# Optimization experiments

Measured on AMD Instinct MI355X. Metric: run time of the kernel, lower is better.

The kernel has to match this reference:

```python
"""Streaming hybrid encoder trunk: one inference step for two request groups sharing weights.

Layer i uses token mixer (i mod 3): 0 = Hawk/Griffin recurrent block (width-4 causal
depthwise conv + RG-LRU, GeLU gate branch), 1 = chunk-banded sliding-window GQA (own chunk
+ 2 previous chunks) with learned per-head attention sinks and the shared T5 relative bias,
2 = FoX forgetting attention (per-frame causal, cumulative log-forget bias). Every layer is
post-normalised with DeepNorm: x <- LN(ALPHA*x + mixer(x)); x <- LN(ALPHA*x + sqrelu_mlp(x)).

Inputs:
  x_prompt (BATCH, SEQ, D_MODEL), x_sample (DEC_BATCH, DEC_SEQ, D_MODEL)
  state_rg_conv  (N_RG, DEC_BATCH, CONV_WIDTH-1, LRU_WIDTH)
  state_rg_h     (N_RG, DEC_BATCH, LRU_WIDTH)
  cache_swa_k/v  (N_SWA, DEC_BATCH, min(WINDOW, PAST_LEN), SWA_KV_HEADS, HEAD_DIM)
  cache_fox_k/v  (N_FOX, DEC_BATCH, PAST_LEN, N_HEADS, HEAD_DIM)
  cache_fox_logf (N_FOX, DEC_BATCH, PAST_LEN, N_HEADS)
  followed by the weights.
Returns the tuple
  (y_prompt (BATCH,SEQ,D), y_sample (DEC_BATCH,DEC_SEQ,D),
   rg_conv_p (N_RG,BATCH,3,LRU_WIDTH), rg_conv_s (N_RG,DEC_BATCH,3,LRU_WIDTH),
   rg_h_p (N_RG,BATCH,LRU_WIDTH), rg_h_s (N_RG,DEC_BATCH,LRU_WIDTH),
   swa_k_p (N_SWA,BATCH,WINDOW,KVH,HD), swa_k_s (N_SWA,DEC_BATCH,WINDOW,KVH,HD),
   swa_v_p, swa_v_s (same shapes as the k entries),
   fox_k_p (N_FOX,BATCH,SEQ,H,HD), fox_k_s (N_FOX,DEC_BATCH,DEC_SEQ,H,HD),
   fox_v_p, fox_v_s (same shapes as the k entries),
   fox_logf_p (N_FOX,BATCH,SEQ,H), fox_logf_s (N_FOX,DEC_BATCH,DEC_SEQ,H)).
"""
import math
import jax, jax.numpy as jnp
from jax import lax

D_MODEL = 1024
BATCH = 4
SEQ = 4096
DEPTH = 4
DEC_BATCH = 16
DEC_SEQ = 64
PAST_LEN = 1024

CHUNK = 64
N_MIXERS = 3
N_RG = (DEPTH + 2) // 3
N_SWA = (DEPTH + 1) // 3
N_FOX = DEPTH // 3
D_FF = 4 * D_MODEL
HEAD_DIM = 64
N_HEADS = D_MODEL // HEAD_DIM
SWA_KV_HEADS = 4
SWA_GROUP = N_HEADS // SWA_KV_HEADS
WINDOW = 128
WIN_CHUNKS = WINDOW // CHUNK
FOX_Q_BLOCK = 128
LRU_WIDTH = D_MODEL
LRU_BLOCKS = 4
LRU_BLOCK_W = LRU_WIDTH // LRU_BLOCKS
CONV_WIDTH = 4
LRU_C = 8.0
N_BUCKETS = 32
MAX_DISTANCE = 128
ALPHA = (2.0 * DEPTH) ** 0.25
BETA = (8.0 * DEPTH) ** -0.25
LN_EPS = 1e-5
ATTN_SCALE = HEAD_DIM ** -0.5


def layer_norm(x, g, b):
    xf = x.astype(jnp.float32)
    mu = jnp.mean(xf, axis=-1, keepdims=True)
    var = jnp.mean(jnp.square(xf - mu), axis=-1, keepdims=True)
    return ((xf - mu) * lax.rsqrt(var + LN_EPS) * g.astype(jnp.float32) + b.astype(jnp.float32)).astype(x.dtype)


def sq_relu_mlp(x, w_up, w_down):
    return jnp.square(jax.nn.relu(x @ w_up)) @ w_down


def _linear_combine(e1, e2):
    a1, b1 = e1
    a2, b2 = e2
    return a1 * a2, a2 * b1 + b2


def rglru_mixer(x, conv_buf, h0, w_in, conv_w, conv_b, gate_w, gate_b, lam, w_out):
    B, T, _ = x.shape
    gate, u = jnp.split(x @ w_in, 2, axis=-1)
    u_pad = jnp.concatenate([conv_buf.astype(u.dtype), u], axis=1)
    conv = conv_b + u_pad[:, 0:T] * conv_w[0]
    for k in range(1, CONV_WIDTH):
        conv = conv + u_pad[:, k:k + T] * conv_w[k]
    new_buf = u_pad[:, T:]
    gates = jnp.einsum('btnd,nde->btne', conv.reshape(B, T, LRU_BLOCKS, LRU_BLOCK_W), gate_w) + gate_b
    gates = jax.nn.sigmoid(gates.astype(jnp.float32))
    r = gates[..., :LRU_BLOCK_W].reshape(B, T, LRU_WIDTH)
    i_g = gates[..., LRU_BLOCK_W:].reshape(B, T, LRU_WIDTH)
    log_a = -LRU_C * r * jax.nn.softplus(-lam.astype(jnp.float32))
    a = jnp.exp(log_a)
    b = jnp.sqrt(-jnp.expm1(2.0 * log_a)) * (i_g * conv.astype(jnp.float32))
    a_cum, b_cum = lax.associative_scan(_linear_combine, (a, b), axis=1)
    h = a_cum * h0.astype(jnp.float32)[:, None, :] + b_cum
    y = (h.astype(x.dtype) * jax.nn.gelu(gate)) @ w_out
    return y, new_buf, h[:, -1].astype(x.dtype)


def t5_relative_bias(rel, table):
    half = N_BUCKETS // 2
    max_exact = half // 2
    n = jnp.abs(rel)
    n_f = jnp.maximum(n, 1).astype(jnp.float32)
    large = max_exact + (jnp.log(n_f / max_exact) / math.log(MAX_DISTANCE / max_exact) * (half - max_exact)).astype(jnp.int32)
    large = jnp.minimum(large, half - 1)
    bucket = jnp.where(rel > 0, half, 0) + jnp.where(n < max_exact, n, large)
    return jnp.transpose(table[bucket].astype(jnp.float32), (2, 0, 1))


def swa_project(x, w_qkv):
    B, T, _ = x.shape
    hq = N_HEADS * HEAD_DIM
    hk = SWA_KV_HEADS * HEAD_DIM
    qkv = x @ w_qkv
    q = qkv[..., :hq].reshape(B, T, SWA_KV_HEADS, SWA_GROUP, HEAD_DIM)
    k = qkv[..., hq:hq + hk].reshape(B, T, SWA_KV_HEADS, HEAD_DIM)
    v = qkv[..., hq + hk:].reshape(B, T, SWA_KV_HEADS, HEAD_DIM)
    return q, k, v


def swa_attend(q, k, v, key_valid, bias, sinks):
    s = jnp.einsum('bnqhgd,bnshd->bnhgqs', q, k).astype(jnp.float32) * ATTN_SCALE
    s = s + bias.reshape(SWA_KV_HEADS, SWA_GROUP, *bias.shape[1:])
    s = jnp.where(key_valid[None, :, None, None, None, :], s, -jnp.inf)
    sink = sinks.astype(jnp.float32).reshape(SWA_KV_HEADS, SWA_GROUP)[:, :, None, None]
    m = jnp.maximum(jnp.max(s, axis=-1, keepdims=True), sink)
    p = jnp.exp(s - m)
    denom = jnp.sum(p, axis=-1, keepdims=True) + jnp.exp(sink - m)
    return jnp.einsum('bnhgqs,bnshd->bnqhgd', (p / denom).astype(v.dtype), v)


def swa_prompt(x, w_qkv, sinks, w_out, table):
    B, T, _ = x.shape
    nc = T // CHUNK
    hist = WIN_CHUNKS * CHUNK
    q, k, v = swa_project(x, w_qkv)
    q = q.reshape(B, nc, CHUNK, SWA_KV_HEADS, SWA_GROUP, HEAD_DIM)

    def band(t):
        tp = jnp.pad(t, ((0, 0), (hist, 0), (0, 0), (0, 0))).reshape(B, nc + WIN_CHUNKS, CHUNK, SWA_KV_HEADS, HEAD_DIM)
        return jnp.concatenate([tp[:, c:c + nc] for c in range(WIN_CHUNKS + 1)], axis=2)

    n_keys = (WIN_CHUNKS + 1) * CHUNK
    key_pos = jnp.arange(nc)[:, None] * CHUNK - hist + jnp.arange(n_keys)[None, :]
    rel = jnp.arange(n_keys)[None, :] - hist - jnp.arange(CHUNK)[:, None]
    o = swa_attend(q, band(k), band(v), key_pos >= 0, t5_relative_bias(rel, table), sinks)
    y = o.reshape(B, T, N_HEADS * HEAD_DIM) @ w_out
    return y, k[:, -WINDOW:], v[:, -WINDOW:]


def swa_sample(x, k_cache, v_cache, w_qkv, sinks, w_out, table):
    B, T, _ = x.shape
    hist = k_cache.shape[1]
    q, k, v = swa_project(x, w_qkv)
    k_all = jnp.concatenate([k_cache.astype(k.dtype), k], axis=1)
    v_all = jnp.concatenate([v_cache.astype(v.dtype), v], axis=1)
    rel = jnp.arange(hist + T)[None, :] - hist - jnp.arange(T)[:, None]
    valid = jnp.ones((1, hist + T), dtype=bool)
    o = swa_attend(q[:, None], k_all[:, None], v_all[:, None], valid, t5_relative_bias(rel, table), sinks)
    y = o.reshape(B, T, N_HEADS * HEAD_DIM) @ w_out
    return y, k_all[:, -hist:], v_all[:, -hist:]


def fox_project(x, w_in, b_f):
    B, T, _ = x.shape
    hd = N_HEADS * HEAD_DIM
    proj = x @ w_in
    q = proj[..., :hd].reshape(B, T, N_HEADS, HEAD_DIM)
    k = proj[..., hd:2 * hd].reshape(B, T, N_HEADS, HEAD_DIM)
    v = proj[..., 2 * hd:3 * hd].reshape(B, T, N_HEADS, HEAD_DIM)
    logf = jax.nn.log_sigmoid(proj[..., 3 * hd:].astype(jnp.float32) + b_f.astype(jnp.float32))
    return q, k, v, logf


def fox_attend(q, cq, qpos, k, v, ck, kpos):
    s = jnp.einsum('bqhd,bshd->bhqs', q, k).astype(jnp.float32) * ATTN_SCALE
    s = s + jnp.swapaxes(cq, 1, 2)[..., :, None] - jnp.swapaxes(ck, 1, 2)[..., None, :]
    s = jnp.where(kpos[None, :] <= qpos[:, None], s, -jnp.inf)
    p = jax.nn.softmax(s, axis=-1)
    return jnp.einsum('bhqs,bshd->bqhd', p.astype(v.dtype), v)


def fox_prompt(x, w_in, b_f, w_out):
    B, T, _ = x.shape
    q, k, v, logf = fox_project(x, w_in, b_f)
    c = jnp.cumsum(logf, axis=1)
    nqb = T // FOX_Q_BLOCK
    pos = jnp.arange(T)
    qb = q.reshape(B, nqb, FOX_Q_BLOCK, N_HEADS, HEAD_DIM).swapaxes(0, 1)
    cqb = c.reshape(B, nqb, FOX_Q_BLOCK, N_HEADS).swapaxes(0, 1)
    pb = pos.reshape(nqb, FOX_Q_BLOCK)
    o = lax.map(lambda blk: fox_attend(blk[0], blk[1], blk[2], k, v, c, pos), (qb, cqb, pb))
    o = o.swapaxes(0, 1).reshape(B, T, N_HEADS * HEAD_DIM)
    return o @ w_out, k, v, logf.astype(x.dtype)


def fox_sample(x, k_cache, v_cache, logf_cache, w_in, b_f, w_out):
    B, T, _ = x.shape
    L = k_cache.shape[1]
    q, k, v, logf = fox_project(x, w_in, b_f)
    k_all = jnp.concatenate([k_cache.astype(k.dtype), k], axis=1)
    v_all = jnp.concatenate([v_cache.astype(v.dtype), v], axis=1)
    c = jnp.cumsum(jnp.concatenate([logf_cache.astype(jnp.float32), logf], axis=1), axis=1)
    pos = jnp.arange(L + T)
    o = fox_attend(q, c[:, L:], pos[L:], k_all, v_all, c, pos)
    return o.reshape(B, T, N_HEADS * HEAD_DIM) @ w_out, k, v, logf.astype(x.dtype)


def setup_inputs(seed: int = 0) -> dict:
    key = jax.random.key(seed)
    ks = jax.random.split(key, 32)

    def nrm(i, shape, scale=1.0):
        return scale * jax.random.normal(ks[i], shape, jnp.float32)

    hd = N_HEADS * HEAD_DIM
    kvd = SWA_KV_HEADS * HEAD_DIM
    swa_rows = min(WINDOW, PAST_LEN)
    lam_u = jax.random.uniform(ks[18], (N_RG, LRU_WIDTH), jnp.float32, 0.9, 0.999)
    lam_s = lam_u ** (1.0 / LRU_C)
    return {
        "x_prompt": nrm(0, (BATCH, SEQ, D_MODEL)),
        "x_sample": nrm(1, (DEC_BATCH, DEC_SEQ, D_MODEL)),
        "state_rg_conv": nrm(2, (N_RG, DEC_BATCH, CONV_WIDTH - 1, LRU_WIDTH)),
        "state_rg_h": nrm(3, (N_RG, DEC_BATCH, LRU_WIDTH), 0.5),
        "cache_swa_k": nrm(4, (N_SWA, DEC_BATCH, swa_rows, SWA_KV_HEADS, HEAD_DIM)),
        "cache_swa_v": nrm(5, (N_SWA, DEC_BATCH, swa_rows, SWA_KV_HEADS, HEAD_DIM), BETA),
        "cache_fox_k": nrm(6, (N_FOX, DEC_BATCH, PAST_LEN, N_HEADS, HEAD_DIM)),
        "cache_fox_v": nrm(7, (N_FOX, DEC_BATCH, PAST_LEN, N_HEADS, HEAD_DIM), BETA),
        "cache_fox_logf": jax.nn.log_sigmoid(2.5 + nrm(8, (N_FOX, DEC_BATCH, PAST_LEN, N_HEADS))),
        "ln_gain": 1.0 + nrm(9, (DEPTH, 2, D_MODEL), 0.01),
        "ln_bias": nrm(10, (DEPTH, 2, D_MODEL), 0.01),
        "ffn_w_up": nrm(11, (DEPTH, D_MODEL, D_FF), D_MODEL ** -0.5),
        "ffn_w_down": nrm(12, (DEPTH, D_FF, D_MODEL), BETA * D_FF ** -0.5),
        "rg_w_in": nrm(13, (N_RG, D_MODEL, 2 * LRU_WIDTH), D_MODEL ** -0.5),
        "rg_conv_w": nrm(14, (N_RG, CONV_WIDTH, LRU_WIDTH), CONV_WIDTH ** -0.5),
        "rg_conv_b": nrm(15, (N_RG, LRU_WIDTH), 0.01),
        "rg_gate_w": nrm(16, (N_RG, LRU_BLOCKS, LRU_BLOCK_W, 2 * LRU_BLOCK_W), LRU_BLOCK_W ** -0.5),
        "rg_gate_b": nrm(17, (N_RG, LRU_BLOCKS, 2 * LRU_BLOCK_W), 0.01),
        "rg_lambda": jnp.log(lam_s) - jnp.log1p(-lam_s),
        "rg_w_out": nrm(19, (N_RG, LRU_WIDTH, D_MODEL), BETA * LRU_WIDTH ** -0.5),
        "swa_w_qkv": jnp.concatenate([nrm(20, (N_SWA, D_MODEL, hd), D_MODEL ** -0.5),
                                      nrm(21, (N_SWA, D_MODEL, kvd), D_MODEL ** -0.5),
                                      nrm(22, (N_SWA, D_MODEL, kvd), BETA * D_MODEL ** -0.5)], axis=-1),
        "swa_sinks": nrm(23, (N_SWA, N_HEADS), 0.5),
        "swa_w_out": nrm(24, (N_SWA, hd, D_MODEL), BETA * hd ** -0.5),
        "rel_bias_table": nrm(25, (N_BUCKETS, N_HEADS), 0.5),
        "fox_w_in": jnp.concatenate([nrm(26, (N_FOX, D_MODEL, 2 * hd), D_MODEL ** -0.5),
                                     nrm(27, (N_FOX, D_MODEL, hd), BETA * D_MODEL ** -0.5),
                                     nrm(28, (N_FOX, D_MODEL, N_HEADS), 0.5 * D_MODEL ** -0.5)], axis=-1),
        "fox_b_f": jax.random.uniform(ks[29], (N_FOX, N_HEADS), jnp.float32, 1.0, 4.0),
        "fox_w_out": nrm(30, (N_FOX, hd, D_MODEL), BETA * hd ** -0.5),
    }


def reference(x_prompt, x_sample, state_rg_conv, state_rg_h, cache_swa_k, cache_swa_v,
              cache_fox_k, cache_fox_v, cache_fox_logf, ln_gain, ln_bias, ffn_w_up, ffn_w_down,
              rg_w_in, rg_conv_w, rg_conv_b, rg_gate_w, rg_gate_b, rg_lambda, rg_w_out,
              swa_w_qkv, swa_sinks, swa_w_out, rel_bias_table, fox_w_in, fox_b_f, fox_w_out):
    xp, xs = x_prompt, x_sample
    B = xp.shape[0]
    rg_conv_p, rg_conv_s, rg_h_p, rg_h_s = [], [], [], []
    swa_k_p, swa_k_s, swa_v_p, swa_v_s = [], [], [], []
    fox_k_p, fox_k_s, fox_v_p, fox_v_s, fox_f_p, fox_f_s = [], [], [], [], [], []
    for i in range(DEPTH):
        kind, j = i % N_MIXERS, i // N_MIXERS
        if kind == 0:
            w = (rg_w_in[j], rg_conv_w[j], rg_conv_b[j], rg_gate_w[j], rg_gate_b[j], rg_lambda[j], rg_w_out[j])
            mp, cb_p, h_p = rglru_mixer(xp, jnp.zeros((B, CONV_WIDTH - 1, LRU_WIDTH), xp.dtype),
                                        jnp.zeros((B, LRU_WIDTH), xp.dtype), *w)
            ms, cb_s, h_s = rglru_mixer(xs, state_rg_conv[j], state_rg_h[j], *w)
            rg_conv_p.append(cb_p); rg_conv_s.append(cb_s); rg_h_p.append(h_p); rg_h_s.append(h_s)
        elif kind == 1:
            mp, kp, vp = swa_prompt(xp, swa_w_qkv[j], swa_sinks[j], swa_w_out[j], rel_bias_table)
            ms, kk, vv = swa_sample(xs, cache_swa_k[j], cache_swa_v[j], swa_w_qkv[j], swa_sinks[j],
                                    swa_w_out[j], rel_bias_table)
            swa_k_p.append(kp); swa_v_p.append(vp); swa_k_s.append(kk); swa_v_s.append(vv)
        else:
            mp, kp, vp, fp = fox_prompt(xp, fox_w_in[j], fox_b_f[j], fox_w_out[j])
            ms, kk, vv, fs = fox_sample(xs, cache_fox_k[j], cache_fox_v[j], cache_fox_logf[j],
                                        fox_w_in[j], fox_b_f[j], fox_w_out[j])
            fox_k_p.append(kp); fox_v_p.append(vp); fox_f_p.append(fp)
            fox_k_s.append(kk); fox_v_s.append(vv); fox_f_s.append(fs)
        xp = layer_norm(ALPHA * xp + mp, ln_gain[i, 0], ln_bias[i, 0])
        xs = layer_norm(ALPHA * xs + ms, ln_gain[i, 0], ln_bias[i, 0])
        xp = layer_norm(ALPHA * xp + sq_relu_mlp(xp, ffn_w_up[i], ffn_w_down[i]), ln_gain[i, 1], ln_bias[i, 1])
        xs = layer_norm(ALPHA * xs + sq_relu_mlp(xs, ffn_w_up[i], ffn_w_down[i]), ln_gain[i, 1], ln_bias[i, 1])
    return (xp, xs,
            jnp.stack(rg_conv_p), jnp.stack(rg_conv_s), jnp.stack(rg_h_p), jnp.stack(rg_h_s),
            jnp.stack(swa_k_p), jnp.stack(swa_k_s), jnp.stack(swa_v_p), jnp.stack(swa_v_s),
            jnp.stack(fox_k_p), jnp.stack(fox_k_s), jnp.stack(fox_v_p), jnp.stack(fox_v_s),
            jnp.stack(fox_f_p), jnp.stack(fox_f_s))
```

## Files before the change

### kernel.hip

```cpp
#include <hip/hip_runtime.h>
#include <cstdio>
#include <cstdint>
#include <cmath>

#ifndef MK_PER_PHASE
#define MK_PER_PHASE 0
#endif

#ifndef ENMASK
#define ENMASK 0xFFFFFFFFu
#endif
#define EN(id) (((ENMASK) >> (id)) & 1u)
#define LAS __attribute__((address_space(3)))
#define GAS __attribute__((address_space(1)))
typedef unsigned short bf16_t;
typedef short bf16x8 __attribute__((ext_vector_type(8)));
typedef short s16x4 __attribute__((ext_vector_type(4)));
typedef float f32x4 __attribute__((ext_vector_type(4)));
typedef float f32x2 __attribute__((ext_vector_type(2)));
typedef float f32x16 __attribute__((ext_vector_type(16)));
typedef unsigned u32x4 __attribute__((ext_vector_type(4)));
typedef unsigned u32x2 __attribute__((ext_vector_type(2)));
typedef __bf16 bf16x2_t __attribute__((ext_vector_type(2)));

constexpr int D = 1024, FF = 4096, NH = 16, HD = 64, KVH = 4;
constexpr int BP = 4, TP = 4096, BS = 16, TS = 64, PAST = 1024, WIN = 128;
constexpr int MP = BP * TP, MS = BS * TS, M = MP + MS;
constexpr int DEPTH = 4;
constexpr float ALPHA = 1.6817928305074290f;
constexpr float LN_EPS = 1e-5f;
constexpr float LOG2E = 1.4426950408889634f;
constexpr float C2 = 0.125f * LOG2E;
constexpr int KSW_ROWS = MP + BS * 192;
constexpr int KFX_ROWS = MP + BS * 1088;

constexpr size_t O_Y = 0;
constexpr size_t O_RGCONV_P = (size_t)M * D;
constexpr size_t O_RGCONV_S = O_RGCONV_P + 2 * BP * 3 * D;
constexpr size_t O_RGH_P = O_RGCONV_S + 2 * BS * 3 * D;
constexpr size_t O_RGH_S = O_RGH_P + 2 * BP * D;
constexpr size_t O_SWAK_P = O_RGH_S + 2 * BS * D;
constexpr size_t O_SWAK_S = O_SWAK_P + (size_t)BP * WIN * 256;
constexpr size_t O_SWAV_P = O_SWAK_S + (size_t)BS * WIN * 256;
constexpr size_t O_SWAV_S = O_SWAV_P + (size_t)BP * WIN * 256;
constexpr size_t O_FOXK = O_SWAV_S + (size_t)BS * WIN * 256;
constexpr size_t O_FOXV = O_FOXK + (size_t)M * D;
constexpr size_t O_FOXF = O_FOXV + (size_t)M * D;
constexpr size_t O_END = O_FOXF + (size_t)M * NH;
static_assert(O_END == 55230464, "output size");

constexpr size_t MiB = 1u << 20;
constexpr size_t WS_CTL = 0, CTL_ZERO_BYTES = 1 * MiB;
constexpr size_t WS_WUP = 2 * MiB, WS_WDOWN = 34 * MiB, WS_WRGIN = 66 * MiB, WS_WRGGATE = 74 * MiB, WS_WRGOUT = 76 * MiB;
constexpr size_t WS_WSWAQKV = 80 * MiB, WS_WSWAOUT = 83 * MiB, WS_WFOXIN = 85 * MiB, WS_WFOXOUT = 91 * MiB;
constexpr size_t WS_XN = 94 * MiB;
constexpr size_t WS_CHA = 128 * MiB, WS_CHB = 130 * MiB;
constexpr size_t WS_LOGF = 132 * MiB, WS_SP8 = 133 * MiB + 512 * 1024;
constexpr size_t WS_CK2P = 134 * MiB, WS_CK2S = 136 * MiB;
constexpr size_t WS_KSW = 138 * MiB, WS_VSW = 148 * MiB;
constexpr size_t WS_BIG = 160 * MiB;
constexpr size_t WS_H = WS_BIG;
constexpr size_t WS_G = WS_BIG, WS_U = WS_BIG + 34 * MiB, WS_CONV = WS_BIG + 102 * MiB, WS_B = WS_BIG + 136 * MiB;
constexpr size_t WS_Q = WS_BIG, WS_KF = WS_BIG + 34 * MiB, WS_VF = WS_BIG + 100 * MiB;
constexpr size_t WS_END = WS_BIG + 204 * MiB;
static_assert((size_t)KSW_ROWS * 256 * 2 <= 10 * MiB && (size_t)KFX_ROWS * 1024 * 2 <= 66 * MiB, "kv buffers");

constexpr int CW_BAR = 4096;

namespace pg8 {
constexpr int BM = 256, BK = 64, HALF = 128, HTB = HALF * BK * 2, STAGE_BYTES = 8 * HTB, NXCD = 8, WGM = 8;
__host__ __device__ __forceinline__ int lds_byte(int r, int c) { const int st = (r >> 4) * 2 + (c >> 5), rr = r & 15, cc = c & 31, ob = rr * 64 + cc * 2; return st * 1024 + (ob ^ (((ob >> 9) & 1) << 5)); }
__host__ __device__ __forceinline__ void stage_rc(int b, int& R, int& C) { const int st = b / 1024, sb = b % 1024, swz = sb ^ (((sb >> 9) & 1) << 5); R = (st >> 1) * 16 + swz / 64; C = (st & 1) * 32 + (swz % 64) / 2; }
__host__ __device__ __forceinline__ int perm32(int rho) { const int n = rho >> 4, i = rho & 15; return 8 * (i >> 2) + 4 * n + (i & 3); }

struct Unit { int pm, pn; };
struct Gemm { const bf16_t* A; const bf16_t* Bt; int M, N, K, lda, a_div, a_stride; };

struct StaticOrder {
    int nM, nN, nwg, G, c;
    __host__ __device__ void init(int M_, int N_, int G_, int c_) { nM = M_ / BM; nN = N_ / BM; nwg = nM * nN; G = G_; c = c_; }
    __host__ __device__ bool next(int i, Unit& u) const {
        const long L = (long)i * G + c; if (L >= nwg) return false;
        int wgid = (int)L; { const int q = nwg / NXCD, r = nwg % NXCD, xcd = wgid % NXCD, off = wgid / NXCD; wgid = (xcd < r ? xcd * (q + 1) : r * (q + 1) + (xcd - r) * q) + off; }
        const int nig = WGM * nN, gid = wgid / nig, fm = gid * WGM, gsz = (nM - fm) < WGM ? (nM - fm) : WGM;
        u.pm = fm + ((wgid % nig) % gsz); u.pn = (wgid % nig) / gsz; return true;
    }
};

__device__ __forceinline__ unsigned cvt_pk_bf16(float lo, float hi) { f32x2 v = {lo, hi}; bf16x2_t b = __builtin_convertvector(v, bf16x2_t); return __builtin_bit_cast(unsigned, b); }

template <class Epi, bool ALIGN_EPI>
__device__ __forceinline__ void gemm_phase(LAS unsigned char* lds, const Gemm g, const StaticOrder& S, const Epi& E) {
    int tid = threadIdx.x; asm volatile("" : "+v"(tid));
    const int wid = __builtin_amdgcn_readfirstlane(tid >> 6), lane = tid & 63, wr = wid >> 2, wc = wid & 3, fr = lane & 15, fq = lane >> 4;
    int K = g.K; asm volatile("" : "+s"(K));
    const int nt = K / BK, lda = g.lda;
    unsigned voffA[2], voffB[2];
#pragma unroll
    for (int i = 0; i < 2; ++i) { int R, C; stage_rc(tid * 16 + i * 8192, R, C); const int Rb = Epi::PERM ? ((R & ~31) + perm32(R & 31)) : R;
        voffA[i] = (unsigned)(R * lda + C) * 2u; voffB[i] = (unsigned)(Rb * K + C) * 2u; }
    const size_t kstep = (size_t)(BK * 2);
    const size_t hstepA = (size_t)HALF * lda * 2, tstepA = 2 * hstepA;
    const size_t hstepB = (size_t)HALF * K * 2, tstepB = 2 * hstepB;
    const unsigned ldsw = (unsigned)wid * 1024u;
    const int aoff = lds_byte(wr * 64 + fr, fq * 8), boff = lds_byte(wc * 32 + fr, fq * 8);
#define PG8_SA(b, h) (((b) * 2 + (h)) * HTB)
#define PG8_SB(b, h) ((4 + (b) * 2 + (h)) * HTB)
#define PG8_STAGE(bufoff, gbase, voff) do { const char* _gb = (const char*)(gbase); asm volatile("" : "+s"(_gb)); _Pragma("unroll") for (int _i = 0; _i < 2; ++_i) \
        __builtin_amdgcn_global_load_lds((const unsigned*)(_gb + (voff)[_i]), (LAS unsigned*)(lds + (bufoff) + ldsw + _i * 8192), 16, 0, 0); } while (0)
#define PG8_LDA(dst, b, h) do { _Pragma("unroll") for (int m = 0; m < 4; ++m) _Pragma("unroll") for (int k = 0; k < 2; ++k) dst[m][k] = *(const LAS bf16x8*)(lds + PG8_SA(b, h) + aoff + m * 2048 + k * 1024); } while (0)
#define PG8_LDB(dst, b, h) do { _Pragma("unroll") for (int n = 0; n < 2; ++n) _Pragma("unroll") for (int k = 0; k < 2; ++k) dst[n][k] = *(const LAS bf16x8*)(lds + PG8_SB(b, h) + boff + n * 2048 + k * 1024); } while (0)
#define PG8_MMA(ai, bj, At, Bt) do { __builtin_amdgcn_s_setprio(1); _Pragma("unroll") for (int m = 0; m < 4; ++m) _Pragma("unroll") for (int n = 0; n < 2; ++n) _Pragma("unroll") for (int k = 0; k < 2; ++k) \
        acc[ai][bj][m][n] = __builtin_amdgcn_mfma_f32_16x16x32_bf16(Bt[n][k], At[m][k], acc[ai][bj][m][n], 0, 0, 0); __builtin_amdgcn_s_setprio(0); } while (0)
#define PG8_WAIT_V(n) asm volatile("s_waitcnt vmcnt(" #n ")" ::: "memory")
#define PG8_WAIT_L(n) asm volatile("s_waitcnt lgkmcnt(" #n ")" ::: "memory")
#define PG8_BAR __builtin_amdgcn_s_barrier()
#define PG8_SCHED __builtin_amdgcn_sched_barrier(0)
#define PG8_APTR(u) ((const char*)g.A + (size_t)(u).pm * tstepA + (size_t)(((u).pn / g.a_div) * g.a_stride) * 2)
#define PG8_BPTR(u) ((const char*)g.Bt + (size_t)(u).pn * tstepB)
    Unit cur, nxt; int ui = 0;
    if (!S.next(0, cur)) return;
    f32x4 acc[2][2][4][2];
#pragma unroll
    for (int a = 0; a < 2; ++a)
#pragma unroll
        for (int b = 0; b < 2; ++b)
#pragma unroll
            for (int m = 0; m < 4; ++m)
#pragma unroll
                for (int n = 0; n < 2; ++n) acc[a][b][m][n] = (f32x4){0.f, 0.f, 0.f, 0.f};
    bf16x8 At[4][2], B0[2][2], B1[2][2];
    const char* cA = PG8_APTR(cur); const char* cB = PG8_BPTR(cur);
    PG8_STAGE(PG8_SB(0, 0), cB, voffB); PG8_STAGE(PG8_SB(0, 1), cB + hstepB, voffB); PG8_STAGE(PG8_SA(0, 0), cA, voffA); PG8_STAGE(PG8_SA(0, 1), cA + hstepA, voffA);
    if (wr == 1) PG8_BAR;
    PG8_WAIT_V(2); PG8_BAR;
    PG8_STAGE(PG8_SB(1, 0), cB + kstep, voffB); PG8_STAGE(PG8_SA(1, 0), cA + kstep, voffA); PG8_STAGE(PG8_SB(1, 1), cB + hstepB + kstep, voffB);
    PG8_WAIT_V(6); PG8_BAR;
    for (;;) {
        const bool has_next = S.next(ui + 1, nxt);
        const char* nA = has_next ? PG8_APTR(nxt) : cA; const char* nB = has_next ? PG8_BPTR(nxt) : cB;
        for (int t = 0; t < nt; t += 2) {
            const bool last = (t == nt - 2);
            const char* a1 = cA + (size_t)(t + 1) * kstep;
            const char* a2 = last ? nA : cA + (size_t)(t + 2) * kstep; const char* b2 = last ? nB : cB + (size_t)(t + 2) * kstep;
            const char* a3 = a2 + kstep; const char* b3 = b2 + kstep;
            PG8_LDB(B0, 0, 0); PG8_LDB(B1, 0, 1); PG8_SCHED; PG8_LDA(At, 0, 0); PG8_STAGE(PG8_SA(1, 1), a1 + hstepA, voffA);
            PG8_WAIT_V(8); PG8_WAIT_L(0); PG8_BAR; PG8_MMA(0, 0, At, B0); PG8_MMA(0, 1, At, B1); PG8_BAR; PG8_SCHED;
            PG8_LDA(At, 0, 1); PG8_STAGE(PG8_SB(0, 0), b2, voffB); PG8_STAGE(PG8_SB(0, 1), b2 + hstepB, voffB); PG8_STAGE(PG8_SA(0, 0), a2, voffA);
            PG8_WAIT_V(8); PG8_WAIT_L(0); PG8_BAR; PG8_MMA(1, 0, At, B0); PG8_MMA(1, 1, At, B1); PG8_BAR; PG8_SCHED;
            PG8_LDB(B0, 1, 0); PG8_LDB(B1, 1, 1); PG8_SCHED; PG8_LDA(At, 1, 0); PG8_STAGE(PG8_SA(0, 1), a2 + hstepA, voffA);
            PG8_WAIT_V(8); PG8_WAIT_L(0); PG8_BAR; PG8_MMA(0, 0, At, B0); PG8_MMA(0, 1, At, B1); PG8_BAR; PG8_SCHED;
            PG8_LDA(At, 1, 1); PG8_STAGE(PG8_SB(1, 0), b3, voffB); PG8_STAGE(PG8_SB(1, 1), b3 + hstepB, voffB); PG8_STAGE(PG8_SA(1, 0), a3, voffA);
            PG8_WAIT_V(8); PG8_WAIT_L(0); PG8_BAR; PG8_MMA(1, 0, At, B0); PG8_MMA(1, 1, At, B1); PG8_BAR; PG8_SCHED;
        }
        if constexpr (ALIGN_EPI) { if (wr == 0) PG8_BAR; }
        E(acc, cur, wr, wc, fr, fq);
        if (!has_next) break;
#pragma unroll
        for (int a = 0; a < 2; ++a)
#pragma unroll
            for (int b = 0; b < 2; ++b)
#pragma unroll
                for (int m = 0; m < 4; ++m)
#pragma unroll
                    for (int n = 0; n < 2; ++n) acc[a][b][m][n] = (f32x4){0.f, 0.f, 0.f, 0.f};
        cur = nxt; cA = nA; cB = nB; ++ui;
        if constexpr (ALIGN_EPI) { if (wr == 1) PG8_BAR; }
    }
    PG8_WAIT_V(0);
    if constexpr (!ALIGN_EPI) { if (wr == 0) PG8_BAR; }
    PG8_BAR;
#undef PG8_SA
#undef PG8_SB
#undef PG8_STAGE
#undef PG8_LDA
#undef PG8_LDB
#undef PG8_MMA
#undef PG8_WAIT_V
#undef PG8_WAIT_L
#undef PG8_BAR
#undef PG8_SCHED
#undef PG8_APTR
#undef PG8_BPTR
}

__device__ __forceinline__ float gelu_tanh(float x) {
    const float z = x * (1.0f + 0.044715f * x * x);
    const float e = __builtin_amdgcn_exp2f(z * (-2.0f * 0.7978845608028654f * LOG2E));
    return x * __builtin_amdgcn_rcpf(1.0f + e);
}
__device__ __forceinline__ u32x4 pack8(const f32x4 v0, const f32x4 v1) { u32x4 w; w.x = cvt_pk_bf16(v0[0], v0[1]); w.y = cvt_pk_bf16(v0[2], v0[3]); w.z = cvt_pk_bf16(v1[0], v1[1]); w.w = cvt_pk_bf16(v1[2], v1[3]); return w; }

struct EpiRgIn {
    static constexpr bool PERM = true;
    bf16_t* G; float* U;
    __device__ __forceinline__ void operator()(const f32x4 (&acc)[2][2][4][2], const Unit& u, int wr, int wc, int fr, int fq) const {
        asm volatile("" : "+v"(fr), "+v"(fq));
        const int row0 = u.pm * BM + wr * 64 + fr; const int colt = u.pn * BM; const bool isU = colt >= D;
        const int col0 = (colt & (D - 1)) + wc * 32 + 8 * fq;
#pragma unroll
        for (int ai = 0; ai < 2; ++ai)
#pragma unroll
            for (int m = 0; m < 4; ++m) { const size_t ro = (size_t)(row0 + ai * HALF + m * 16) * D + col0;
#pragma unroll
                for (int bj = 0; bj < 2; ++bj) { const f32x4 v0 = acc[ai][bj][m][0], v1 = acc[ai][bj][m][1];
                    if (isU) { *(f32x4*)(U + ro + bj * HALF) = v0; *(f32x4*)(U + ro + bj * HALF + 4) = v1; }
                    else { f32x4 g0, g1;
#pragma unroll
                        for (int e = 0; e < 4; ++e) { g0[e] = gelu_tanh(v0[e]); g1[e] = gelu_tanh(v1[e]); }
                        *(u32x4*)(G + ro + bj * HALF) = pack8(g0, g1); } }
                asm volatile("" ::: "memory"); }
    }
};
struct EpiGates {
    static constexpr bool PERM = false;
    const float* gate_b; const float* sp8; const bf16_t* CONV; float* Aout; float* Bout;
    __device__ __forceinline__ void operator()(const f32x4 (&acc)[2][2][4][2], const Unit& u, int wr, int wc, int fr, int fq) const {
        asm volatile("" : "+v"(fr), "+v"(fq));
        const int nb = u.pn >> 1, pn2 = u.pn & 1; const int row0 = u.pm * BM + wr * 64 + fr;
#pragma unroll
        for (int n = 0; n < 2; ++n) { const int c = pn2 * 128 + wc * 32 + 16 * n + 4 * fq; const int ch = nb * 256 + c;
            const f32x4 gbr = *(const f32x4*)(gate_b + nb * 512 + c), gbi = *(const f32x4*)(gate_b + nb * 512 + 256 + c), s8 = *(const f32x4*)(sp8 + ch);
#pragma unroll
            for (int ai = 0; ai < 2; ++ai)
#pragma unroll
                for (int m = 0; m < 4; ++m) { const size_t ro = (size_t)(row0 + ai * HALF + m * 16) * D + ch;
                    const f32x4 rp = acc[ai][0][m][n] + gbr, ip = acc[ai][1][m][n] + gbi;
                    const u32x2 cw = *(const u32x2*)(CONV + ro);
                    float cv[4]; cv[0] = __uint_as_float(cw.x << 16); cv[1] = __uint_as_float(cw.x & 0xffff0000u); cv[2] = __uint_as_float(cw.y << 16); cv[3] = __uint_as_float(cw.y & 0xffff0000u);
                    f32x4 av, bv;
#pragma unroll
                    for (int e = 0; e < 4; ++e) {
                        const float r = __builtin_amdgcn_rcpf(1.0f + __builtin_amdgcn_exp2f(-LOG2E * rp[e])), ig = __builtin_amdgcn_rcpf(1.0f + __builtin_amdgcn_exp2f(-LOG2E * ip[e]));
                        const float la = -r * s8[e]; av[e] = __builtin_amdgcn_exp2f(LOG2E * la);
                        const float y = 2.0f * la;
                        const float ser = -y * (1.0f + y * (0.5f + y * (0.16666667f + y * 0.041666668f)));
                        const float dir = 1.0f - __builtin_amdgcn_exp2f(LOG2E * y);
                        const float om = (y > -0.0625f) ? ser : dir;
                        bv[e] = __builtin_sqrtf(om) * (ig * cv[e]); }
                    *(f32x4*)(Aout + ro) = av; *(f32x4*)(Bout + ro) = bv;
                    asm volatile("" ::: "memory"); } }
    }
};
struct EpiResid {
    static constexpr bool PERM = false;
    float* X;
    __device__ __forceinline__ void operator()(const f32x4 (&acc)[2][2][4][2], const Unit& u, int wr, int wc, int fr, int fq) const {
        asm volatile("" : "+v"(fr), "+v"(fq));
        const int row0 = u.pm * BM + wr * 64 + fr, col0 = u.pn * BM + wc * 32 + 4 * fq;
#pragma unroll
        for (int ai = 0; ai < 2; ++ai)
#pragma unroll
            for (int m = 0; m < 4; ++m) { float* xr = X + (size_t)(row0 + ai * HALF + m * 16) * D + col0;
#pragma unroll
                for (int bj = 0; bj < 2; ++bj)
#pragma unroll
                    for (int n = 0; n < 2; ++n) { f32x4* p = (f32x4*)(xr + bj * HALF + n * 16); const f32x4 x = *p; *p = x * ALPHA + acc[ai][bj][m][n]; }
                if (m & 1) asm volatile("" ::: "memory"); }
    }
};
struct EpiSqRelu {
    static constexpr bool PERM = true;
    bf16_t* Hb;
    __device__ __forceinline__ void operator()(const f32x4 (&acc)[2][2][4][2], const Unit& u, int wr, int wc, int fr, int fq) const {
        asm volatile("" : "+v"(fr), "+v"(fq));
        const int row0 = u.pm * BM + wr * 64 + fr, col0 = u.pn * BM + wc * 32 + 8 * fq;
#pragma unroll
        for (int ai = 0; ai < 2; ++ai)
#pragma unroll
            for (int m = 0; m < 4; ++m) { bf16_t* hr = Hb + (size_t)(row0 + ai * HALF + m * 16) * FF + col0;
#pragma unroll
                for (int bj = 0; bj < 2; ++bj) { f32x4 v0 = acc[ai][bj][m][0], v1 = acc[ai][bj][m][1];
#pragma unroll
                    for (int e = 0; e < 4; ++e) { const float a = fmaxf(v0[e], 0.f), b = fmaxf(v1[e], 0.f); v0[e] = a * a; v1[e] = b * b; }
                    *(u32x4*)(hr + bj * HALF) = pack8(v0, v1); }
                asm volatile("" ::: "memory"); }
    }
};
struct EpiSwaQkv {
    static constexpr bool PERM = true;
    bf16_t* Q; bf16_t* Kb; bf16_t* Vb; float* outKp; float* outKs; float* outVp; float* outVs;
    __device__ __forceinline__ void operator()(const f32x4 (&acc)[2][2][4][2], const Unit& u, int wr, int wc, int fr, int fq) const {
        asm volatile("" : "+v"(fr), "+v"(fq));
        const int row0 = u.pm * BM + wr * 64 + fr; const int cl = wc * 32 + 8 * fq;
        if (u.pn < 4) {
#pragma unroll
            for (int ai = 0; ai < 2; ++ai)
#pragma unroll
                for (int m = 0; m < 4; ++m) { bf16_t* qr = Q + (size_t)(row0 + ai * HALF + m * 16) * D + u.pn * BM + cl;
#pragma unroll
                    for (int bj = 0; bj < 2; ++bj) *(u32x4*)(qr + bj * HALF) = pack8(acc[ai][bj][m][0] * C2, acc[ai][bj][m][1] * C2);
                    asm volatile("" ::: "memory"); }
        } else {
            bf16_t* KV = (u.pn == 4) ? Kb : Vb; float* op = (u.pn == 4) ? outKp : outVp; float* os = (u.pn == 4) ? outKs : outVs;
#pragma unroll
            for (int ai = 0; ai < 2; ++ai)
#pragma unroll
                for (int m = 0; m < 4; ++m) { const int row = row0 + ai * HALF + m * 16; int krow; float* fo = nullptr;
                    if (row < MP) { krow = row; const int b = row >> 12, t = row & (TP - 1); if (t >= TP - WIN) fo = op + (size_t)(b * WIN + (t - (TP - WIN))) * 256; }
                    else { const int rs = row - MP, b = rs >> 6, t = rs & 63; krow = MP + b * 192 + 128 + t; fo = os + (size_t)(b * WIN + 64 + t) * 256; }
#pragma unroll
                    for (int bj = 0; bj < 2; ++bj) { const f32x4 v0 = acc[ai][bj][m][0], v1 = acc[ai][bj][m][1];
                        *(u32x4*)(KV + (size_t)krow * 256 + cl + bj * HALF) = pack8(v0, v1);
                        if (fo) { *(f32x4*)(fo + cl + bj * HALF) = v0; *(f32x4*)(fo + cl + bj * HALF + 4) = v1; } }
                    asm volatile("" ::: "memory"); }
        }
    }
};
struct EpiFoxIn {
    static constexpr bool PERM = true;
    bf16_t* Q; bf16_t* Kb; bf16_t* Vb; float* outK; float* outV;
    __device__ __forceinline__ void operator()(const f32x4 (&acc)[2][2][4][2], const Unit& u, int wr, int wc, int fr, int fq) const {
        asm volatile("" : "+v"(fr), "+v"(fq));
        const int row0 = u.pm * BM + wr * 64 + fr; const int cl = (u.pn & 3) * BM + wc * 32 + 8 * fq;
        if (u.pn < 4) {
#pragma unroll
            for (int ai = 0; ai < 2; ++ai)
#pragma unroll
                for (int m = 0; m < 4; ++m) { bf16_t* qr = Q + (size_t)(row0 + ai * HALF + m * 16) * D + cl;
#pragma unroll
                    for (int bj = 0; bj < 2; ++bj) *(u32x4*)(qr + bj * HALF) = pack8(acc[ai][bj][m][0] * C2, acc[ai][bj][m][1] * C2);
                    asm volatile("" ::: "memory"); }
        } else {
            bf16_t* KV = (u.pn < 8) ? Kb : Vb; float* of = (u.pn < 8) ? outK : outV;
#pragma unroll
            for (int ai = 0; ai < 2; ++ai)
#pragma unroll
                for (int m = 0; m < 4; ++m) { const int row = row0 + ai * HALF + m * 16;
                    const int krow = (u.pm < MP / BM) ? row : row + (((row - MP) >> 6) + 1) * PAST;
#pragma unroll
                    for (int bj = 0; bj < 2; ++bj) { const f32x4 v0 = acc[ai][bj][m][0], v1 = acc[ai][bj][m][1];
                        *(u32x4*)(KV + (size_t)krow * D + cl + bj * HALF) = pack8(v0, v1);
                        float* fo = of + (size_t)row * D + cl + bj * HALF; *(f32x4*)fo = v0; *(f32x4*)(fo + 4) = v1; }
                    asm volatile("" ::: "memory"); }
        }
    }
};
}

namespace att {
constexpr int SLOTB = 8192, NSLOT = 3;
constexpr int L_K = 0, L_V = NSLOT * SLOTB, L_WS = 2 * NSLOT * SLOTB, L_OST = L_WS + 8 * 256, L_AUX = L_OST + 8 * 4096;
constexpr int AUX_BYTES = 17408;
static_assert(L_AUX + AUX_BYTES <= 131072, "attention LDS");
typedef LAS const char* lcp;
__device__ __forceinline__ int crow(int r, int hi) { return (r & 3) + 8 * (r >> 2) + 4 * hi; }
__device__ __forceinline__ void glds16(const void* gsrc, unsigned lds_dst) { unsigned keep;
    asm volatile("s_mov_b32 %0, m0\n\ts_mov_b32 m0, %2\n\ts_nop 0\n\tglobal_load_lds_dwordx4 %1, off\n\ts_mov_b32 m0, %0" : "=&s"(keep) : "v"(gsrc), "s"(lds_dst) : "memory"); }
#define ATT_WAIT_BAR(N) asm volatile("s_waitcnt vmcnt(" #N ") lgkmcnt(0)\n\ts_barrier" ::: "memory")
typedef short v4i16_t __attribute__((ext_vector_type(4)));
__device__ __forceinline__ s16x4 vtr(lcp p) { return __builtin_bit_cast(s16x4, __builtin_amdgcn_ds_read_tr16_b64_v4i16((LAS v4i16_t*)p)); }

template <int MODE>
__device__ __forceinline__ void attn_unit(LAS unsigned char* shm, const bf16_t* Qw, bf16_t* Ow, int qpitch, const bf16_t* Kb, const bf16_t* Vb, int kvpitch,
                                          int t0, int t1, bool active, int qpos0w  ,
                                          const float* aux_src, int aux_n, float m_init, int tbl_off  ) {
    int tid = threadIdx.x; asm volatile("" : "+v"(tid));
    const int lane = tid & 63, r32 = lane & 31, hi = lane >> 5; const int wid = __builtin_amdgcn_readfirstlane(tid >> 6);
    const unsigned lds0 = (unsigned)(uintptr_t)shm;
    LAS float* wsf = (LAS float*)(shm + L_WS) + wid * 64;
    LAS float* aux = (LAS float*)(shm + L_AUX);
    if (MODE == 0) { for (int i = tid; i < aux_n; i += 512) aux[i] = aux_src[i]; }
    const bf16_t* ksrc = Kb + (size_t)lane * kvpitch + wid * 8;
    const bf16_t* vsrc = Vb + (size_t)(16 * (wid & 3) + (lane >> 2)) * kvpitch + (wid >> 2) * 32 + (lane & 3) * 8;
    const unsigned kdst = lds0 + L_K + wid * 1024, vdst = lds0 + L_V + wid * 1024;
#define DMA_KV(t, slot) do { glds16(ksrc + (size_t)(t) * 64 * kvpitch, (unsigned)__builtin_amdgcn_readfirstlane(kdst + (slot) * SLOTB)); \
                             glds16(vsrc + (size_t)(t) * 64 * kvpitch, (unsigned)__builtin_amdgcn_readfirstlane(vdst + (slot) * SLOTB)); } while (0)
    DMA_KV(t0, 0);
    bf16x8 qr[4];
    if (active) {
#pragma unroll
        for (int d0 = 0; d0 < 4; ++d0) qr[d0] = *(const bf16x8*)(Qw + (size_t)r32 * qpitch + d0 * 16 + hi * 8);
    } else {
#pragma unroll
        for (int d0 = 0; d0 < 4; ++d0) qr[d0] = (bf16x8){0, 0, 0, 0, 0, 0, 0, 0};
    }
    float mhat = m_init, l_reg = (MODE == 1 && hi == 0) ? 1.0f : 0.0f;
    f32x16 o[2]; o[0] = (f32x16){}; o[1] = (f32x16){};
    const int qpos = qpos0w + r32;
    const lcp kp0 = (lcp)shm + L_K + hi * 1024 + r32 * 16;
    const lcp vp0 = (lcp)shm + L_V + ((lane >> 4) & 1) * 32 + (lane & 3) * 8 + (4 * hi + ((lane & 15) >> 2)) * 64;
    int slot = 0;
    for (int t = t0; t < t1; ++t) {
        const int nslot = (slot == NSLOT - 1) ? 0 : slot + 1;
        if (t + 1 < t1) { DMA_KV(t + 1, nslot); ATT_WAIT_BAR(2); } else { ATT_WAIT_BAR(0); }
        const bool need = active && (MODE == 1 || 64 * t <= qpos0w + 31);
        if (need) {
            const lcp kp = kp0 + slot * SLOTB; const lcp vp = vp0 + slot * SLOTB;
            f32x16 p0, p1;
            if (MODE == 0) {
                const LAS f32x4* cb = (const LAS f32x4*)(aux + 64 * t + 4 * hi);
#pragma unroll
                for (int g = 0; g < 4; ++g) { const f32x4 a = cb[2 * g], b = cb[2 * g + 8];
#pragma unroll
                    for (int e = 0; e < 4; ++e) { p0[4 * g + e] = -a[e]; p1[4 * g + e] = -b[e]; } }
            } else {
                const LAS float* tb = (const LAS float*)((lcp)shm + L_AUX + tbl_off) + (64 * t + 63 - qpos);
#pragma unroll
                for (int r = 0; r < 16; ++r) { p0[r] = tb[crow(r, hi)]; p1[r] = tb[crow(r, hi) + 32]; }
            }
#pragma unroll
            for (int d0 = 0; d0 < 4; ++d0) {
                const bf16x8 b0 = *(const LAS bf16x8*)(kp + d0 * 2048);
                const bf16x8 b1 = *(const LAS bf16x8*)(kp + d0 * 2048 + 512);
                p0 = __builtin_amdgcn_mfma_f32_32x32x16_bf16(b0, qr[d0], p0, 0, 0, 0);
                p1 = __builtin_amdgcn_mfma_f32_32x32x16_bf16(b1, qr[d0], p1, 0, 0, 0);
            }
            if (MODE == 0 && 64 * t + 63 > qpos0w) {
                const int kb = 64 * t + 4 * hi;
#pragma unroll
                for (int r = 0; r < 16; ++r) { const int kv = kb + (r & 3) + 8 * (r >> 2); if (kv > qpos) p0[r] = -INFINITY; if (kv + 32 > qpos) p1[r] = -INFINITY; }
            }
            float rm = fmaxf(p0[0], p1[0]);
#pragma unroll
            for (int r = 1; r < 16; ++r) rm = fmaxf(rm, fmaxf(p0[r], p1[r]));
            { auto rr = __builtin_amdgcn_permlane32_swap(__float_as_uint(rm), __float_as_uint(rm), false, false); rm = fmaxf(__uint_as_float(rr[0]), __uint_as_float(rr[1])); }
            const float mnew = fmaxf(mhat, rm);
            const float f = __builtin_amdgcn_exp2f(mhat - mnew);
            float sacc = 0.f;
#pragma unroll
            for (int r = 0; r < 16; ++r) { p0[r] = __builtin_amdgcn_exp2f(p0[r] - mnew); p1[r] = __builtin_amdgcn_exp2f(p1[r] - mnew); sacc += p0[r] + p1[r]; }
            l_reg = l_reg * f + sacc;
            if (__any(mnew > mhat)) {
                if (hi == 0) wsf[r32] = f;
#pragma unroll
                for (int d_ = 0; d_ < 2; ++d_)
#pragma unroll
                    for (int r = 0; r < 16; ++r) o[d_][r] *= wsf[crow(r, hi)];
            }
            mhat = mnew;
            bf16x8 pa[4];
            { u32x4 w;
              w = (u32x4){pg8::cvt_pk_bf16(p0[0], p0[1]), pg8::cvt_pk_bf16(p0[2], p0[3]), pg8::cvt_pk_bf16(p0[4], p0[5]), pg8::cvt_pk_bf16(p0[6], p0[7])}; pa[0] = __builtin_bit_cast(bf16x8, w);
              w = (u32x4){pg8::cvt_pk_bf16(p0[8], p0[9]), pg8::cvt_pk_bf16(p0[10], p0[11]), pg8::cvt_pk_bf16(p0[12], p0[13]), pg8::cvt_pk_bf16(p0[14], p0[15])}; pa[1] = __builtin_bit_cast(bf16x8, w);
              w = (u32x4){pg8::cvt_pk_bf16(p1[0], p1[1]), pg8::cvt_pk_bf16(p1[2], p1[3]), pg8::cvt_pk_bf16(p1[4], p1[5]), pg8::cvt_pk_bf16(p1[6], p1[7])}; pa[2] = __builtin_bit_cast(bf16x8, w);
              w = (u32x4){pg8::cvt_pk_bf16(p1[8], p1[9]), pg8::cvt_pk_bf16(p1[10], p1[11]), pg8::cvt_pk_bf16(p1[12], p1[13]), pg8::cvt_pk_bf16(p1[14], p1[15])}; pa[3] = __builtin_bit_cast(bf16x8, w); }
#pragma unroll
            for (int d0 = 0; d0 < 2; ++d0)
#pragma unroll
                for (int ks = 0; ks < 4; ++ks) {
                    const s16x4 lo = vtr(vp + d0 * 4096 + ks * 1024), hh = vtr(vp + d0 * 4096 + ks * 1024 + 512);
                    const bf16x8 vf = (bf16x8){lo[0], lo[1], lo[2], lo[3], hh[0], hh[1], hh[2], hh[3]};
                    o[d0] = __builtin_amdgcn_mfma_f32_32x32x16_bf16(pa[ks], vf, o[d0], 0, 0, 0);
                }
        }
        slot = nslot;
    }
    if (active) {
        { auto rr = __builtin_amdgcn_permlane32_swap(__float_as_uint(l_reg), __float_as_uint(l_reg), false, false); l_reg = __uint_as_float(rr[0]) + __uint_as_float(rr[1]); }
        if (hi == 0) wsf[32 + r32] = l_reg;
        float rli[16];
#pragma unroll
        for (int r = 0; r < 16; ++r) rli[r] = __builtin_amdgcn_rcpf(wsf[32 + crow(r, hi)]);
        LAS bf16_t* stg = (LAS bf16_t*)(shm + L_OST) + wid * 2048;
#pragma unroll
        for (int r = 0; r < 16; ++r) { const int orow = crow(r, hi);
#pragma unroll
            for (int d0 = 0; d0 < 2; ++d0) { const float v = o[d0][r] * rli[r]; stg[orow * 64 + d0 * 32 + r32] = (bf16_t)(pg8::cvt_pk_bf16(v, v) & 0xffffu); } }
#pragma unroll
        for (int i = 0; i < 4; ++i) { const int row = i * 8 + (lane >> 3), ch = lane & 7; const u32x4 v = *(const LAS u32x4*)(stg + row * 64 + ch * 8); *(u32x4*)(Ow + (size_t)row * qpitch + ch * 8) = v; }
    }
    asm volatile("s_waitcnt lgkmcnt(0)\n\ts_barrier" ::: "memory");
#undef DMA_KV
}
#undef ATT_WAIT_BAR
}

#define XB_TMO      128
#define XB_XCNT(j)  (256  + 64 * (j))
#define XB_XSUB(j)  (1280 + 64 * (j))
#define XB_XGEN(j)  (2304 + 64 * (j))
#define XB_TOP      3328
#define XB_TOPGEN   3392
#define XCD_BAR_WORDS 3456
#define XB_SPIN_CAP (1u << 18)
__device__ __forceinline__ unsigned xb_ld(unsigned* p)              { return __hip_atomic_load(p, __ATOMIC_RELAXED, __HIP_MEMORY_SCOPE_AGENT); }
__device__ __forceinline__ unsigned xb_add(unsigned* p, unsigned v) { return __hip_atomic_fetch_add(p, v, __ATOMIC_RELAXED, __HIP_MEMORY_SCOPE_AGENT); }
__device__ __forceinline__ unsigned xb_xcc_id() { return (unsigned)__builtin_amdgcn_s_getreg((3 << 11) | 20) & 0xFu; }
#define XB_SPIN(cond, bar) do { unsigned _sp = 0; while (cond) { __builtin_amdgcn_s_sleep(1); \
    if ((++_sp & 255u) == 0u) { if (xb_ld(&(bar)[XB_TMO])) break; if (_sp > XB_SPIN_CAP) { atomicAdd(&(bar)[XB_TMO], 1u); break; } } } } while (0)
struct XcdBarrier { unsigned* bar; unsigned x; volatile LAS unsigned* st; };
__device__ __forceinline__ XcdBarrier xcd_barrier_post(unsigned* bar, volatile LAS unsigned* st) {
    XcdBarrier b; b.bar = bar; b.x = xb_xcc_id(); b.st = st;
    if (threadIdx.x == 0) (void)xb_add(&bar[XB_XCNT(b.x)], 1u);
    return b;
}
__device__ __forceinline__ void xcd_barrier_complete(unsigned* bar, unsigned x, unsigned& nloc, unsigned& nx) {
    const unsigned G = gridDim.x * gridDim.y * gridDim.z;
    unsigned sum, cnt, mine, sp = 0u;
    for (;;) {
        sum = 0u; cnt = 0u; mine = 0u;
#pragma unroll
        for (unsigned j = 0; j < 16; ++j) { const unsigned c = xb_ld(&bar[XB_XCNT(j)]); sum += c; cnt += (c > 0u) ? 1u : 0u; mine = (j == x) ? c : mine; }
        if (sum == G) break;
        __builtin_amdgcn_s_sleep(1);
        if ((++sp & 255u) == 0u) { if (xb_ld(&bar[XB_TMO])) break; if (sp > XB_SPIN_CAP) { atomicAdd(&bar[XB_TMO], 1u); break; } }
    }
    nloc = mine > 0u ? mine : 1u; nx = cnt > 0u ? cnt : 1u;
}
__device__ __forceinline__ void xcd_barrier(const XcdBarrier& b) {
    asm volatile("s_waitcnt vmcnt(0)" ::: "memory");
    __syncthreads();
    if (threadIdx.x == 0) {
        unsigned* bar = b.bar;
        __builtin_amdgcn_s_waitcnt(0);
        unsigned nloc = b.st[0], nx = b.st[1];
        if (nloc == 0u) { xcd_barrier_complete(bar, b.x, nloc, nx); b.st[0] = nloc; b.st[1] = nx; }
        const unsigned old = xb_add(&bar[XB_XSUB(b.x)], 1u);
        const unsigned gen = old / nloc;
        if (old + 1u == (gen + 1u) * nloc) {
            __builtin_amdgcn_fence(__ATOMIC_RELEASE, "agent");
            asm volatile("s_waitcnt vmcnt(0)" ::: "memory");
            const unsigned og = xb_add(&bar[XB_TOP], 1u);
            const unsigned tg = og / nx;
            if (og + 1u == (tg + 1u) * nx) xb_add(&bar[XB_TOPGEN], 1u);
            else XB_SPIN(xb_ld(&bar[XB_TOPGEN]) == tg, bar);
            __builtin_amdgcn_fence(__ATOMIC_ACQUIRE, "agent");
            xb_add(&bar[XB_XGEN(b.x)], 1u);
            asm volatile("s_waitcnt vmcnt(0)" ::: "memory");
        } else {
            XB_SPIN(xb_ld(&bar[XB_XGEN(b.x)]) == gen, bar);
            __builtin_amdgcn_fence(__ATOMIC_ACQUIRE, "agent");
            asm volatile("s_waitcnt vmcnt(0)" ::: "memory");
        }
    }
    __syncthreads();
}

#define LDS_WAIT() asm volatile("s_waitcnt lgkmcnt(0)" ::: "memory")
__device__ __forceinline__ unsigned f2bf(float f) { unsigned u = __builtin_bit_cast(unsigned, f); return (u + 0x7fffu + ((u >> 16) & 1u)) >> 16; }
__device__ __forceinline__ unsigned pk2(float lo, float hi) { return pg8::cvt_pk_bf16(lo, hi); }
__device__ __forceinline__ float wave_sum(float v) {
#pragma unroll
    for (int o = 1; o < 64; o <<= 1) v += __shfl_xor(v, o);
    return v;
}
__device__ __forceinline__ void transpose_item(const float* W, int ldw, int K, bf16_t* WT, int dest_row, int k0, int n0, LAS float* scr, int lane) {
#pragma unroll 8
    for (int i = 0; i < 32; ++i) { const int kk = 2 * i + (lane >> 5); scr[kk * 33 + (lane & 31)] = W[(size_t)(k0 + kk) * ldw + n0 + (lane & 31)]; }
    LDS_WAIT(); asm volatile("" ::: "memory");
    const int c = lane & 7;
#pragma unroll
    for (int j = 0; j < 4; ++j) { const int n = (lane >> 3) + 8 * j; const LAS float* s = scr + (8 * c) * 33 + n;
        u32x4 o; o.x = pk2(s[0 * 33], s[1 * 33]); o.y = pk2(s[2 * 33], s[3 * 33]); o.z = pk2(s[4 * 33], s[5 * 33]); o.w = pk2(s[6 * 33], s[7 * 33]);
        *(u32x4*)(WT + (size_t)(dest_row + n) * K + k0 + 8 * c) = o; }
    LDS_WAIT(); asm volatile("" ::: "memory");
}
template <bool GATE>
__device__ __forceinline__ bool transpose_family(int& r, const float* W, int ldw, size_t sstride, int K, int N, int cnt, bf16_t* WT, LAS float* scr, int lane) {
    const int per = (K / 64) * (N / 32);
    if (r >= per * cnt) { r -= per * cnt; return false; }
    const int mi = r / per, it = r % per, nblk = N / 32, kb = it / nblk, nb = it % nblk, n0 = 32 * nb;
    int dest = n0;
    if (GATE) { const int ch = n0 & 255; dest = (ch >> 7) * 256 + ((n0 >> 8) ? 128 : 0) + (ch & 127); }
    transpose_item(W + (size_t)mi * sstride, ldw, K, WT + (size_t)mi * N * K, dest, 64 * kb, n0, scr, lane);
    return true;
}
__device__ __forceinline__ void ln_row(f32x4 (&v)[4], const float* g, const float* b, int lane) {
    float s = 0.f;
#pragma unroll
    for (int j = 0; j < 4; ++j) s += (v[j].x + v[j].y) + (v[j].z + v[j].w);
    const float mean = wave_sum(s) * (1.f / D); float s2 = 0.f;
#pragma unroll
    for (int j = 0; j < 4; ++j) { v[j] = v[j] - mean; s2 += (v[j].x * v[j].x + v[j].y * v[j].y) + (v[j].z * v[j].z + v[j].w * v[j].w); }
    const float rstd = 1.f / sqrtf(wave_sum(s2) * (1.f / D) + LN_EPS);
#pragma unroll
    for (int j = 0; j < 4; ++j) { const f32x4 gg = *(const f32x4*)(g + 4 * lane + 256 * j), bb = *(const f32x4*)(b + 4 * lane + 256 * j); v[j] = v[j] * rstd * gg + bb; }
}
__device__ __forceinline__ void store_row_bf16(bf16_t* orow, const f32x4 (&v)[4], int lane) {
    u32x2* o8 = (u32x2*)orow + lane;
#pragma unroll
    for (int j = 0; j < 4; ++j) { u32x2 w; w.x = pk2(v[j].x, v[j].y); w.y = pk2(v[j].z, v[j].w); o8[64 * j] = w; }
}

constexpr int RING_BYTES = 131072, LDSCTL_OFF = RING_BYTES, MISC_OFF = LDSCTL_OFF + 320, LDS_BYTES = 147456;
constexpr int NPH = 36;
struct Args { const float* in[27]; float* out; unsigned char* ws; int ph_lo, ph_hi; };
enum { I_XP = 0, I_XS, I_RGCONV, I_RGH, I_CSWAK, I_CSWAV, I_CFOXK, I_CFOXV, I_CFOXF, I_LNG, I_LNB, I_WUP, I_WDOWN, I_RGWIN, I_RGCONVW, I_RGCONVB, I_RGGATEW, I_RGGATEB,
       I_RGLAM, I_RGWOUT, I_SWAQKV, I_SWASINK, I_SWAWOUT, I_RELTAB, I_FOXWIN, I_FOXBF, I_FOXWOUT };

__global__ void __launch_bounds__(512, 2) fwd_megakernel(Args args) {
    extern __shared__ __attribute__((aligned(16))) unsigned char lds_raw[];
    LAS unsigned char* lds = (LAS unsigned char*)lds_raw;
    volatile LAS unsigned* MISC = (volatile LAS unsigned*)(lds + MISC_OFF);
    const int G = gridDim.x, NGW = G * 8;
    unsigned* ctl = (unsigned*)(args.ws + WS_CTL);
    for (int u = threadIdx.x; u < (LDS_BYTES - LDSCTL_OFF) / 4; u += 512) ((LAS unsigned*)(lds + LDSCTL_OFF))[u] = 0u;
    __syncthreads();
    XcdBarrier bar; bar.bar = ctl + CW_BAR; bar.x = 0; bar.st = nullptr;
    if (!MK_PER_PHASE) bar = xcd_barrier_post(ctl + CW_BAR, MISC + 8);
    const int lo = args.ph_lo, hi = args.ph_hi;

#define WUP ((bf16_t*)(args.ws + WS_WUP))
#define WDOWN ((bf16_t*)(args.ws + WS_WDOWN))
#define WRGIN ((bf16_t*)(args.ws + WS_WRGIN))
#define WRGGATE ((bf16_t*)(args.ws + WS_WRGGATE))
#define WRGOUT ((bf16_t*)(args.ws + WS_WRGOUT))
#define WSWAQKV ((bf16_t*)(args.ws + WS_WSWAQKV))
#define WSWAOUT ((bf16_t*)(args.ws + WS_WSWAOUT))
#define WFOXIN ((bf16_t*)(args.ws + WS_WFOXIN))
#define WFOXOUT ((bf16_t*)(args.ws + WS_WFOXOUT))
#define XN ((bf16_t*)(args.ws + WS_XN))
#define X (args.out + O_Y)
#define CHA ((float*)(args.ws + WS_CHA))
#define CHB ((float*)(args.ws + WS_CHB))
#define LOGF ((float*)(args.ws + WS_LOGF))
#define SP8 ((float*)(args.ws + WS_SP8))
#define CK2P ((float*)(args.ws + WS_CK2P))
#define CK2S ((float*)(args.ws + WS_CK2S))
#define KSW ((bf16_t*)(args.ws + WS_KSW))
#define VSW ((bf16_t*)(args.ws + WS_VSW))
#define HB ((bf16_t*)(args.ws + WS_H))
#define GB ((bf16_t*)(args.ws + WS_G))
#define UB ((float*)(args.ws + WS_U))
#define AB ((float*)(args.ws + WS_U))
#define CONVB ((bf16_t*)(args.ws + WS_CONV))
#define HG ((bf16_t*)(args.ws + WS_CONV))
#define BB ((float*)(args.ws + WS_B))
#define QB ((bf16_t*)(args.ws + WS_Q))
#define KF ((bf16_t*)(args.ws + WS_KF))
#define VF ((bf16_t*)(args.ws + WS_VF))
#define OUT (args.out)
    int ph = 0;
#define PH_BEGIN if (ph >= lo && ph < hi) { int bx = blockIdx.x; asm volatile("" : "+s"(bx)); int tid = threadIdx.x; asm volatile("" : "+v"(tid)); const int lane = tid & 63; const int wave = __builtin_amdgcn_readfirstlane(tid >> 6); const int vcu = (G % 8 == 0) ? (bx % 8) * (G / 8) + bx / 8 : bx; const int gw = vcu * 8 + wave; (void)gw; (void)lane;
#define PH_END   if (ph + 1 < hi) xcd_barrier(bar); } ++ph;

    PH_BEGIN if (EN(0))
    {
        LAS float* scr = (LAS float*)(lds + wave * 16384);
        constexpr int NITEMS = (45 * 1024 * 1024 + 512 * 1024) / 2048;
        for (int it = gw; it < NITEMS; it += NGW) {
            int r = it;
            if (transpose_family<false>(r, args.in[I_WUP], FF, (size_t)D * FF, D, FF, 4, WUP, scr, lane)) continue;
            if (transpose_family<false>(r, args.in[I_WDOWN], D, (size_t)D * FF, FF, D, 4, WDOWN, scr, lane)) continue;
            if (transpose_family<false>(r, args.in[I_RGWIN], 2 * D, (size_t)D * 2 * D, D, 2 * D, 2, WRGIN, scr, lane)) continue;
            if (transpose_family<true>(r, args.in[I_RGGATEW], 512, (size_t)256 * 512, 256, 512, 8, WRGGATE, scr, lane)) continue;
            if (transpose_family<false>(r, args.in[I_RGWOUT], D, (size_t)D * D, D, D, 2, WRGOUT, scr, lane)) continue;
            if (transpose_family<false>(r, args.in[I_SWAQKV], 1536, 0, D, 1536, 1, WSWAQKV, scr, lane)) continue;
            if (transpose_family<false>(r, args.in[I_SWAWOUT], D, 0, D, D, 1, WSWAOUT, scr, lane)) continue;
            if (transpose_family<false>(r, args.in[I_FOXWIN], 3088, 0, D, 3072, 1, WFOXIN, scr, lane)) continue;
            transpose_family<false>(r, args.in[I_FOXWOUT], D, 0, D, D, 1, WFOXOUT, scr, lane);
        }
        for (int m = gw; m < M; m += NGW) {
            const float* xr = (m < MP) ? args.in[I_XP] + (size_t)m * D : args.in[I_XS] + (size_t)(m - MP) * D;
            f32x4 v[4];
#pragma unroll
            for (int j = 0; j < 4; ++j) v[j] = *(const f32x4*)(xr + 4 * lane + 256 * j);
#pragma unroll
            for (int j = 0; j < 4; ++j) *(f32x4*)(X + (size_t)m * D + 4 * lane + 256 * j) = v[j];
            store_row_bf16(XN + (size_t)m * D, v, lane);
        }
        for (int i = gw * 64 + lane; i < 2 * BS * WIN * 64; i += NGW * 64) {
            const int which = i / (BS * WIN * 64), e = i % (BS * WIN * 64), b = e / (WIN * 64), r = (e / 64) % WIN, c = (e % 64) * 4;
            const float* src = args.in[which ? I_CSWAV : I_CSWAK] + (size_t)e * 4;
            const f32x4 v = *(const f32x4*)src;
            bf16_t* dst = (which ? VSW : KSW) + (size_t)(MP + b * 192 + r) * 256 + c;
            u32x2 w; w.x = pk2(v.x, v.y); w.y = pk2(v.z, v.w); *(u32x2*)dst = w;
            if (r >= 64) *(f32x4*)(OUT + (which ? O_SWAV_S : O_SWAK_S) + (size_t)(b * WIN + r - 64) * 256 + c) = v;
        }
    }
    PH_END

#pragma nounroll
    for (int layer = 0; layer < DEPTH; ++layer) {
        const int kind = layer % 3, j = layer / 3;
#pragma nounroll
        for (int half = 0; half < 2; ++half) {
            const bf16_t* resA; const bf16_t* resW; int resK;
            if (half == 0) {
                if (kind == 0) {
                    PH_BEGIN if (EN(1))
                    { pg8::Gemm g{XN, WRGIN + (size_t)j * 2 * D * D, M, 2 * D, D, D, 1 << 20, 0}; pg8::StaticOrder S; S.init(M, 2 * D, G, bx);
                      pg8::EpiRgIn E{GB, UB}; pg8::gemm_phase<pg8::EpiRgIn, true>(lds, g, S, E); }
                    PH_END
                    PH_BEGIN if (EN(2))
                    {
                        const float* cw = args.in[I_RGCONVW] + (size_t)j * 4 * D; const float* cb = args.in[I_RGCONVB] + (size_t)j * D;
                        if (vcu == 0) for (int c = tid; c < D; c += 512) SP8[c] = 8.0f * log1pf(expf(-args.in[I_RGLAM][(size_t)j * D + c]));
                        for (int m = gw; m < M; m += NGW) {
                            int b, t, T; const float* st = nullptr; float* oc;
                            if (m < MP) { b = m >> 12; t = m & (TP - 1); T = TP; oc = OUT + O_RGCONV_P + (size_t)(j * BP + b) * 3 * D; }
                            else { const int rs = m - MP; b = rs >> 6; t = rs & 63; T = TS; st = args.in[I_RGCONV] + (size_t)(j * BS + b) * 3 * D; oc = OUT + O_RGCONV_S + (size_t)(j * BS + b) * 3 * D; }
#pragma unroll
                            for (int jj = 0; jj < 4; ++jj) { const int c = 4 * lane + 256 * jj;
                                f32x4 acc = *(const f32x4*)(cb + c); f32x4 ucur;
#pragma unroll
                                for (int k = 0; k < 4; ++k) { const int tt = t - 3 + k; f32x4 uv;
                                    if (tt >= 0) uv = *(const f32x4*)(UB + (size_t)(m - 3 + k) * D + c);
                                    else if (st) uv = *(const f32x4*)(st + (size_t)(tt + 3) * D + c);
                                    else uv = (f32x4){0.f, 0.f, 0.f, 0.f};
                                    acc += uv * *(const f32x4*)(cw + k * D + c); if (k == 3) ucur = uv; }
                                u32x2 w; w.x = pk2(acc.x, acc.y); w.y = pk2(acc.z, acc.w); *(u32x2*)(CONVB + (size_t)m * D + c) = w;
                                if (t >= T - 3) *(f32x4*)(oc + (size_t)(t - (T - 3)) * D + c) = ucur; }
                        }
                    }
                    PH_END
                    PH_BEGIN if (EN(3))
                    { pg8::Gemm g{CONVB, WRGGATE + (size_t)j * 2048 * 256, M, 2048, 256, D, 2, 256}; pg8::StaticOrder S; S.init(M, 2048, G, bx);
                      pg8::EpiGates E{args.in[I_RGGATEB] + (size_t)j * 2048, SP8, CONVB, AB, BB}; pg8::gemm_phase<pg8::EpiGates, true>(lds, g, S, E); }
                    PH_END
                    PH_BEGIN if (EN(4))
                    {
                        for (int it = bx; it < 272 * 2; it += G) { const int chunk = it >> 1, ch = (it & 1) * 512 + tid; const size_t base = (size_t)chunk * 64 * D + ch;
                            float P = 1.f, Sv = 0.f;
#pragma unroll 8
                            for (int t = 0; t < 64; ++t) { const float a = AB[base + (size_t)t * D], b = BB[base + (size_t)t * D]; Sv = a * Sv + b; P *= a; }
                            CHA[chunk * D + ch] = P; CHB[chunk * D + ch] = Sv; }
                    }
                    PH_END
                    PH_BEGIN if (EN(5))
                    {
                        for (int it = bx; it < 272 * 2; it += G) { const int chunk = it >> 1, ch = (it & 1) * 512 + tid; const size_t base = (size_t)chunk * 64 * D + ch;
                            float h; bool lastc; float* oh;
                            if (chunk < 256) { const int b = chunk >> 6, c = chunk & 63; h = 0.f;
                                for (int cc = 0; cc < c; ++cc) h = CHA[(b * 64 + cc) * D + ch] * h + CHB[(b * 64 + cc) * D + ch];
                                lastc = (c == 63); oh = OUT + O_RGH_P + (size_t)(j * BP + b) * D + ch; }
                            else { const int b = chunk - 256; h = args.in[I_RGH][(size_t)(j * BS + b) * D + ch]; lastc = true; oh = OUT + O_RGH_S + (size_t)(j * BS + b) * D + ch; }
#pragma unroll 8
                            for (int t = 0; t < 64; ++t) { const float a = AB[base + (size_t)t * D], b = BB[base + (size_t)t * D]; h = a * h + b;
                                const float gt = __uint_as_float((unsigned)GB[base + (size_t)t * D] << 16); HG[base + (size_t)t * D] = (bf16_t)f2bf(h * gt); }
                            if (lastc) *oh = h; }
                    }
                    PH_END
                    resA = HG; resW = WRGOUT + (size_t)j * D * D; resK = D;
                } else if (kind == 1) {
                    PH_BEGIN if (EN(6))
                    { pg8::Gemm g{XN, WSWAQKV, M, 1536, D, D, 1 << 20, 0}; pg8::StaticOrder S; S.init(M, 1536, G, bx);
                      pg8::EpiSwaQkv E{QB, KSW, VSW, OUT + O_SWAK_P, OUT + O_SWAK_S, OUT + O_SWAV_P, OUT + O_SWAV_S}; pg8::gemm_phase<pg8::EpiSwaQkv, true>(lds, g, S, E); }
                    PH_END
                    PH_BEGIN if (EN(7))
                    {
                        LAS float* tbl = (LAS float*)(lds + att::L_AUX);
                        for (int i = tid; i < 16 * 256; i += 512) { const int h = i >> 8, idx = i & 255; const int rel = idx - 191; const int n = rel < 0 ? -rel : rel;
                            int val; if (n < 8) val = n; else { val = 2 + (31 - __builtin_clz((unsigned)(n * n))); if (val > 15) val = 15; }
                            const int bucket = (rel > 0 ? 16 : 0) + val;
                            tbl[i] = (idx < 255) ? args.in[I_RELTAB][bucket * NH + h] * LOG2E : 0.f; }
                        __syncthreads();
                        for (int u = vcu; u < 1088; u += G) {
                            int m0, kr0, t0, kvh;
                            if (u < 1024) { const int b = u >> 8, c = (u >> 2) & 63; kvh = u & 3; m0 = b * TP + c * 64; kr0 = b * TP + (c - 2) * 64; t0 = c >= 2 ? 0 : 2 - c; }
                            else { const int us = u - 1024, b = us >> 2; kvh = us & 3; m0 = MP + b * 64; kr0 = MP + b * 192; t0 = 0; }
                            const int hd = kvh * 4 + (wave >> 1); const int mw = m0 + (wave & 1) * 32;
                            const float sink2 = args.in[I_SWASINK][hd] * LOG2E;
                            att::attn_unit<1>(lds, QB + (size_t)mw * D + hd * 64, QB + (size_t)mw * D + hd * 64, D, KSW + (ptrdiff_t)kr0 * 256 + kvh * 64, VSW + (ptrdiff_t)kr0 * 256 + kvh * 64, 256,
                                              t0, 3, true, (wave & 1) * 32, nullptr, 0, sink2, hd * 1024);
                        }
                    }
                    PH_END
                    resA = QB; resW = WSWAOUT; resK = D;
                } else {
                    PH_BEGIN if (EN(8))
                    { pg8::Gemm g{XN, WFOXIN, M, 3072, D, D, 1 << 20, 0}; pg8::StaticOrder S; S.init(M, 3072, G, bx);
                      pg8::EpiFoxIn E{QB, KF, VF, OUT + O_FOXK, OUT + O_FOXV}; pg8::gemm_phase<pg8::EpiFoxIn, true>(lds, g, S, E); }
                    PH_END
                    PH_BEGIN if (EN(9))
                    {
                        for (int s = gw; s < 64 + 256; s += NGW) {
                            if (s < 64) { const int b = s >> 4, h = s & 15; const float* src = LOGF + ((size_t)b * TP + 64 * lane) * NH + h;
                                float sum = 0.f;
                                for (int i = 0; i < 64; ++i) sum += src[(size_t)i * NH];
                                float incl = sum;
#pragma unroll
                                for (int o = 1; o < 64; o <<= 1) { const float v = __shfl_up(incl, o); if (lane >= o) incl += v; }
                                float run = incl - sum; float* dst = CK2P + (size_t)s * TP + 64 * lane;
                                for (int i = 0; i < 64; ++i) { run += src[(size_t)i * NH]; dst[i] = run * LOG2E; } }
                            else { const int ss = s - 64, b = ss >> 4, h = ss & 15; const float* cf = args.in[I_CFOXF] + (size_t)b * PAST * NH + h; const float* nf = LOGF + (size_t)(MP + b * 64) * NH + h;
                                float sum = 0.f;
                                for (int i = 0; i < 17; ++i) { const int p = 17 * lane + i; sum += (p < PAST) ? cf[(size_t)p * NH] : nf[(size_t)(p - PAST) * NH]; }
                                float incl = sum;
#pragma unroll
                                for (int o = 1; o < 64; o <<= 1) { const float v = __shfl_up(incl, o); if (lane >= o) incl += v; }
                                float run = incl - sum; float* dst = CK2S + (size_t)ss * 1088 + 17 * lane;
                                for (int i = 0; i < 17; ++i) { const int p = 17 * lane + i; run += (p < PAST) ? cf[(size_t)p * NH] : nf[(size_t)(p - PAST) * NH]; dst[i] = run * LOG2E; } }
                        }
                    }
                    PH_END
                    PH_BEGIN if (EN(10))
                    {
                        for (int i = 0; ; ++i) {
                            const int u = i * G + vcu; if (u >= 1024 + 256) break;
                            if (u < 1024) { const int uu = u & 255, ii = u >> 8, bh = uu >> 2, s0 = 2 * (uu & 3); const int qb = (ii == 0) ? s0 : (ii == 1) ? 15 - s0 : (ii == 2) ? s0 + 1 : 14 - s0;
                                const int b = bh >> 4, h = bh & 15; const size_t mw = (size_t)b * TP + 256 * qb + 32 * wave;
                                att::attn_unit<0>(lds, QB + mw * D + h * 64, QB + mw * D + h * 64, D, KF + (size_t)b * TP * D + h * 64, VF + (size_t)b * TP * D + h * 64, D,
                                                  0, 4 * qb + 4, true, 256 * qb + 32 * wave, CK2P + (size_t)bh * TP, 256 * (qb + 1), -INFINITY, 0); }
                            else { const int us = u - 1024, b = us >> 4, h = us & 15; const size_t mw = (size_t)MP + b * 64 + 32 * (wave & 1);
                                att::attn_unit<0>(lds, QB + mw * D + h * 64, QB + mw * D + h * 64, D, KF + (size_t)(MP + b * 1088) * D + h * 64, VF + (size_t)(MP + b * 1088) * D + h * 64, D,
                                                  0, 17, wave < 2, PAST + 32 * wave, CK2S + (size_t)us * 1088, 1088, -INFINITY, 0); }
                        }
                    }
                    PH_END
                    resA = QB; resW = WFOXOUT; resK = D;
                }
            } else {
                PH_BEGIN if (EN(11))
                { pg8::Gemm g{XN, WUP + (size_t)layer * D * FF, M, FF, D, D, 1 << 20, 0}; pg8::StaticOrder S; S.init(M, FF, G, bx);
                  pg8::EpiSqRelu E{HB}; pg8::gemm_phase<pg8::EpiSqRelu, true>(lds, g, S, E); }
                PH_END
                resA = HB; resW = WDOWN + (size_t)layer * D * FF; resK = FF;
            }
            PH_BEGIN if (EN(12))
            { pg8::Gemm g{resA, resW, M, D, resK, resK, 1 << 20, 0}; pg8::StaticOrder S; S.init(M, D, G, bx);
              pg8::EpiResid E{X}; pg8::gemm_phase<pg8::EpiResid, true>(lds, g, S, E); }
            PH_END
            PH_BEGIN if (EN(13))
            {
                const float* lg = args.in[I_LNG] + (size_t)(layer * 2 + half) * D; const float* lb = args.in[I_LNB] + (size_t)(layer * 2 + half) * D;
                const bool fox_next = (layer == 1 && half == 1);
                LAS float* wfl = (LAS float*)lds;
                if (fox_next) {
                    for (int k = tid; k < D; k += 512) { const float* s = args.in[I_FOXWIN] + (size_t)k * 3088 + 3072; LAS float* d = wfl + ((k & 3) * 256 + (k >> 2)) * 20;
#pragma unroll
                        for (int q = 0; q < 4; ++q) *(LAS f32x4*)(d + 4 * q) = *(const f32x4*)(s + 4 * q); }
                    __syncthreads();
                }
                for (int m = gw; m < M; m += NGW) {
                    f32x4 v[4];
#pragma unroll
                    for (int jj = 0; jj < 4; ++jj) v[jj] = *(const f32x4*)(X + (size_t)m * D + 4 * lane + 256 * jj);
                    ln_row(v, lg, lb, lane);
#pragma unroll
                    for (int jj = 0; jj < 4; ++jj) *(f32x4*)(X + (size_t)m * D + 4 * lane + 256 * jj) = v[jj];
                    store_row_bf16(XN + (size_t)m * D, v, lane);
                    if (fox_next) {
                        f32x4 dacc[4] = {{0.f, 0.f, 0.f, 0.f}, {0.f, 0.f, 0.f, 0.f}, {0.f, 0.f, 0.f, 0.f}, {0.f, 0.f, 0.f, 0.f}};
#pragma unroll
                        for (int jj = 0; jj < 4; ++jj)
#pragma unroll
                            for (int e = 0; e < 4; ++e) { const LAS float* wr_ = wfl + (e * 256 + 64 * jj + lane) * 20; const float xv = v[jj][e];
#pragma unroll
                                for (int q = 0; q < 4; ++q) dacc[q] += xv * *(const LAS f32x4*)(wr_ + 4 * q); }
                        float mine = 0.f;
#pragma unroll
                        for (int q = 0; q < 4; ++q)
#pragma unroll
                            for (int e = 0; e < 4; ++e) { const float sfull = wave_sum(dacc[q][e]); if (lane == 4 * q + e) mine = sfull; }
                        if (lane < NH) { const float z = mine + args.in[I_FOXBF][lane]; const float lf = fminf(z, 0.f) - log1pf(__expf(-fabsf(z)));
                            LOGF[(size_t)m * NH + lane] = lf; OUT[O_FOXF + (size_t)m * NH + lane] = lf; }
                    }
                }
                if (fox_next) {
                    for (size_t i = (size_t)gw * 64 + lane; i < (size_t)2 * BS * PAST * (D / 8); i += (size_t)NGW * 64) {
                        const int which = (int)(i / ((size_t)BS * PAST * (D / 8))); const size_t e = i % ((size_t)BS * PAST * (D / 8)); const int b = (int)(e / (PAST * (D / 8))), pos = (int)((e / (D / 8)) % PAST), c = (int)(e % (D / 8)) * 8;
                        const float* src = args.in[which ? I_CFOXV : I_CFOXK] + e * 8;
                        const f32x4 v0 = *(const f32x4*)src, v1 = *(const f32x4*)(src + 4);
                        *(u32x4*)((which ? VF : KF) + (size_t)(MP + b * 1088 + pos) * D + c) = pg8::pack8(v0, v1);
                    }
                }
            }
            PH_END
        }
    }
#undef PH_BEGIN
#undef PH_END
}

extern "C" void kernel_launch(void* const* d_in, const int* in_sizes, int n_in, void* d_out, int out_size, void* d_ws, size_t ws_size, hipStream_t stream) {
    static int grid = 0;
    if (grid == 0) {
        if (n_in != 27 || in_sizes[0] != MP * D || (size_t)out_size != O_END || ws_size < WS_END) {
            fprintf(stderr, "kernel_launch: unexpected problem: n_in %d in0 %d out %d ws %zu (need %zu); nothing launched\n", n_in, n_in > 0 ? in_sizes[0] : -1, out_size, ws_size, (size_t)WS_END); grid = -1; return; }
        int dev = 0, cus = 0, per_cu = 0;
        if (hipGetDevice(&dev) != hipSuccess || hipDeviceGetAttribute(&cus, hipDeviceAttributeMultiprocessorCount, dev) != hipSuccess) { grid = -1; return; }
        if (hipFuncSetAttribute((const void*)fwd_megakernel, hipFuncAttributeMaxDynamicSharedMemorySize, LDS_BYTES) != hipSuccess) { fprintf(stderr, "kernel_launch: hipFuncSetAttribute failed\n"); grid = -1; return; }
        if (hipOccupancyMaxActiveBlocksPerMultiprocessor(&per_cu, (const void*)fwd_megakernel, 512, LDS_BYTES) != hipSuccess || per_cu < 1) {
            fprintf(stderr, "kernel_launch: occupancy query reports %d workgroups per CU; nothing launched\n", per_cu); (void)hipGetLastError(); grid = -1; return; }
        (void)hipGetLastError();
        grid = cus;
    }
    if (grid < 0) return;
    if (hipMemsetAsync((char*)d_ws + WS_CTL, 0, CTL_ZERO_BYTES, stream) != hipSuccess) { fprintf(stderr, "kernel_launch: memset failed\n"); return; }
    Args a{};
    for (int i = 0; i < 27; ++i) a.in[i] = (const float*)d_in[i];
    a.out = (float*)d_out; a.ws = (unsigned char*)d_ws;
#if MK_PER_PHASE
    for (int p = 0; p < NPH; ++p) { a.ph_lo = p; a.ph_hi = p + 1; hipLaunchKernelGGL(fwd_megakernel, dim3(grid), dim3(512), LDS_BYTES, stream, a); }
#else
    a.ph_lo = 0; a.ph_hi = NPH;
    hipLaunchKernelGGL(fwd_megakernel, dim3(grid), dim3(512), LDS_BYTES, stream, a);
#endif
    const hipError_t le = hipPeekAtLastError();
    if (le != hipSuccess) fprintf(stderr, "kernel_launch: launch failed: %s\n", hipGetErrorName(le));
}
```

Before: 3.617 ms.

## Split-K small GEMM path for sample rows, separate attention output buffer

Each big GEMM phase now covers only the prompt rows with the 256-tile pipelined kernel. The 1024 decode-sample rows are handled by a new register-direct 64x64 GEMM that splits K across the 8 waves and reduces the partial sums through LDS. This is meant to avoid padding and tile-quantisation waste on the small sample group, at the cost of extra syncthreads and LDS reductions. Attention outputs now go to a separate OB buffer instead of overwriting Q in place. The change also adds REPMASK/XBAR macros that repeat phases or add extra barriers for profiling; both default off.

```diff
diff --git a/kernel.hip b/kernel.hip
--- a/kernel.hip
+++ b/kernel.hip
@@ -11,6 +11,13 @@
 #define ENMASK 0xFFFFFFFFu
 #endif
 #define EN(id) (((ENMASK) >> (id)) & 1u)
+#ifndef REPMASK
+#define REPMASK 0u
+#endif
+#ifndef XBAR
+#define XBAR 0
+#endif
+#define NREP(id) (1 + (int)(((REPMASK) >> (id)) & 1u))
 #define LAS __attribute__((address_space(3)))
 #define GAS __attribute__((address_space(1)))
 typedef unsigned short bf16_t;
@@ -62,6 +69,7 @@
 constexpr size_t WS_H = WS_BIG;
 constexpr size_t WS_G = WS_BIG, WS_U = WS_BIG + 34 * MiB, WS_CONV = WS_BIG + 102 * MiB, WS_B = WS_BIG + 136 * MiB;
 constexpr size_t WS_Q = WS_BIG, WS_KF = WS_BIG + 34 * MiB, WS_VF = WS_BIG + 100 * MiB;
+constexpr size_t WS_O = WS_BIG + 166 * MiB;
 constexpr size_t WS_END = WS_BIG + 204 * MiB;
 static_assert((size_t)KSW_ROWS * 256 * 2 <= 10 * MiB && (size_t)KFX_ROWS * 1024 * 2 <= 66 * MiB, "kv buffers");
 
@@ -192,8 +200,15 @@
 __device__ __forceinline__ u32x4 pack8(const f32x4 v0, const f32x4 v1) { u32x4 w; w.x = cvt_pk_bf16(v0[0], v0[1]); w.y = cvt_pk_bf16(v0[2], v0[3]); w.z = cvt_pk_bf16(v1[0], v1[1]); w.w = cvt_pk_bf16(v1[2], v1[3]); return w; }
 
 struct EpiRgIn {
-    static constexpr bool PERM = true;
+    static constexpr bool PERM = true, PAIRED = false;
     bf16_t* G; float* U;
+    __device__ __forceinline__ void small(int row, int col, const f32x4 v0, const f32x4 v1) const {
+        if (col >= D) { float* p = U + (size_t)row * D + (col - D); *(f32x4*)p = v0; *(f32x4*)(p + 4) = v1; }
+        else { f32x4 g0, g1;
+#pragma unroll
+            for (int e = 0; e < 4; ++e) { g0[e] = gelu_tanh(v0[e]); g1[e] = gelu_tanh(v1[e]); }
+            *(u32x4*)(G + (size_t)row * D + col) = pack8(g0, g1); }
+    }
     __device__ __forceinline__ void operator()(const f32x4 (&acc)[2][2][4][2], const Unit& u, int wr, int wc, int fr, int fq) const {
         asm volatile("" : "+v"(fr), "+v"(fq));
         const int row0 = u.pm * BM + wr * 64 + fr; const int colt = u.pn * BM; const bool isU = colt >= D;
@@ -213,8 +228,25 @@
     }
 };
 struct EpiGates {
-    static constexpr bool PERM = false;
+    static constexpr bool PERM = false, PAIRED = true;
     const float* gate_b; const float* sp8; const bf16_t* CONV; float* Aout; float* Bout;
+    __device__ __forceinline__ void small(int row, int ch, const f32x4 r4, const f32x4 i4) const {
+        const int nb = ch >> 8, c = ch & 255; const size_t ro = (size_t)row * D + ch;
+        const f32x4 rp = r4 + *(const f32x4*)(gate_b + nb * 512 + c), ip = i4 + *(const f32x4*)(gate_b + nb * 512 + 256 + c), s8 = *(const f32x4*)(sp8 + ch);
+        const u32x2 cw = *(const u32x2*)(CONV + ro);
+        float cv[4]; cv[0] = __uint_as_float(cw.x << 16); cv[1] = __uint_as_float(cw.x & 0xffff0000u); cv[2] = __uint_as_float(cw.y << 16); cv[3] = __uint_as_float(cw.y & 0xffff0000u);
+        f32x4 av, bv;
+#pragma unroll
+        for (int e = 0; e < 4; ++e) {
+            const float r = __builtin_amdgcn_rcpf(1.0f + __builtin_amdgcn_exp2f(-LOG2E * rp[e])), ig = __builtin_amdgcn_rcpf(1.0f + __builtin_amdgcn_exp2f(-LOG2E * ip[e]));
+            const float la = -r * s8[e]; av[e] = __builtin_amdgcn_exp2f(LOG2E * la);
+            const float y = 2.0f * la;
+            const float ser = -y * (1.0f + y * (0.5f + y * (0.16666667f + y * 0.041666668f)));
+            const float dir = 1.0f - __builtin_amdgcn_exp2f(LOG2E * y);
+            const float om = (y > -0.0625f) ? ser : dir;
+            bv[e] = __builtin_sqrtf(om) * (ig * cv[e]); }
+        *(f32x4*)(Aout + ro) = av; *(f32x4*)(Bout + ro) = bv;
+    }
     __device__ __forceinline__ void operator()(const f32x4 (&acc)[2][2][4][2], const Unit& u, int wr, int wc, int fr, int fq) const {
         asm volatile("" : "+v"(fr), "+v"(fq));
         const int nb = u.pn >> 1, pn2 = u.pn & 1; const int row0 = u.pm * BM + wr * 64 + fr;
@@ -243,8 +275,11 @@
     }
 };
 struct EpiResid {
-    static constexpr bool PERM = false;
+    static constexpr bool PERM = false, PAIRED = false;
     float* X;
+    __device__ __forceinline__ void small(int row, int col, const f32x4 v0, const f32x4 v1) const {
+        f32x4* p = (f32x4*)(X + (size_t)row * D + col); const f32x4 x0 = p[0], x1 = p[1]; p[0] = x0 * ALPHA + v0; p[1] = x1 * ALPHA + v1;
+    }
     __device__ __forceinline__ void operator()(const f32x4 (&acc)[2][2][4][2], const Unit& u, int wr, int wc, int fr, int fq) const {
         asm volatile("" : "+v"(fr), "+v"(fq));
         const int row0 = u.pm * BM + wr * 64 + fr, col0 = u.pn * BM + wc * 32 + 4 * fq;
@@ -260,8 +295,13 @@
     }
 };
 struct EpiSqRelu {
-    static constexpr bool PERM = true;
+    static constexpr bool PERM = true, PAIRED = false;
     bf16_t* Hb;
+    __device__ __forceinline__ void small(int row, int col, f32x4 v0, f32x4 v1) const {
+#pragma unroll
+        for (int e = 0; e < 4; ++e) { const float a = fmaxf(v0[e], 0.f), b = fmaxf(v1[e], 0.f); v0[e] = a * a; v1[e] = b * b; }
+        *(u32x4*)(Hb + (size_t)row * FF + col) = pack8(v0, v1);
+    }
     __device__ __forceinline__ void operator()(const f32x4 (&acc)[2][2][4][2], const Unit& u, int wr, int wc, int fr, int fq) const {
         asm volatile("" : "+v"(fr), "+v"(fq));
         const int row0 = u.pm * BM + wr * 64 + fr, col0 = u.pn * BM + wc * 32 + 8 * fq;
@@ -278,8 +318,14 @@
     }
 };
 struct EpiSwaQkv {
-    static constexpr bool PERM = true;
+    static constexpr bool PERM = true, PAIRED = false;
     bf16_t* Q; bf16_t* Kb; bf16_t* Vb; float* outKp; float* outKs; float* outVp; float* outVs;
+    __device__ __forceinline__ void small(int row, int col, const f32x4 v0, const f32x4 v1) const {
+        if (col < D) { *(u32x4*)(Q + (size_t)row * D + col) = pack8(v0 * C2, v1 * C2); return; }
+        const bool isK = col < D + 256; const int c = (col - D) & 255; const int rs = row - MP, b = rs >> 6, t = rs & 63;
+        *(u32x4*)((isK ? Kb : Vb) + (size_t)(MP + b * 192 + 128 + t) * 256 + c) = pack8(v0, v1);
+        float* fo = (isK ? outKs : outVs) + (size_t)(b * WIN + 64 + t) * 256 + c; *(f32x4*)fo = v0; *(f32x4*)(fo + 4) = v1;
+    }
     __device__ __forceinline__ void operator()(const f32x4 (&acc)[2][2][4][2], const Unit& u, int wr, int wc, int fr, int fq) const {
         asm volatile("" : "+v"(fr), "+v"(fq));
         const int row0 = u.pm * BM + wr * 64 + fr; const int cl = wc * 32 + 8 * fq;
@@ -308,8 +354,14 @@
     }
 };
 struct EpiFoxIn {
-    static constexpr bool PERM = true;
+    static constexpr bool PERM = true, PAIRED = false;
     bf16_t* Q; bf16_t* Kb; bf16_t* Vb; float* outK; float* outV;
+    __device__ __forceinline__ void small(int row, int col, const f32x4 v0, const f32x4 v1) const {
+        if (col < D) { *(u32x4*)(Q + (size_t)row * D + col) = pack8(v0 * C2, v1 * C2); return; }
+        const bool isK = col < 2 * D; const int c = col & (D - 1); const int krow = row + (((row - MP) >> 6) + 1) * PAST;
+        *(u32x4*)((isK ? Kb : Vb) + (size_t)krow * D + c) = pack8(v0, v1);
+        float* fo = (isK ? outK : outV) + (size_t)row * D + c; *(f32x4*)fo = v0; *(f32x4*)(fo + 4) = v1;
+    }
     __device__ __forceinline__ void operator()(const f32x4 (&acc)[2][2][4][2], const Unit& u, int wr, int wc, int fr, int fq) const {
         asm volatile("" : "+v"(fr), "+v"(fq));
         const int row0 = u.pm * BM + wr * 64 + fr; const int cl = (u.pn & 3) * BM + wc * 32 + 8 * fq;
@@ -336,6 +388,76 @@
         }
     }
 };
+
+template <class Epi>
+__device__ __forceinline__ void sgemm_phase(LAS unsigned char* lds, const bf16_t* A, int lda, const bf16_t* Bt, int K_, int N, int row_base, int first, int stride, const Epi& E) {
+    int tid = threadIdx.x; asm volatile("" : "+v"(tid));
+    int K = K_; asm volatile("" : "+s"(K));
+    const int wid = __builtin_amdgcn_readfirstlane(tid >> 6), lane = tid & 63, fr = lane & 15, fq = lane >> 4;
+    constexpr int NRT = MS / 64; const int nitems = NRT * (N / 64), nks = K / 64;
+    constexpr int SLOT = 64 * 68 * 4;
+    for (int it = first; it < nitems; it += stride) {
+        const int rt = it % NRT, ct = it / NRT;
+        int brow0, bstr2, acol0;
+        if (Epi::PAIRED) { const int nb = ct >> 3, cl = (ct & 7) * 32; brow0 = nb * 512 + (cl >> 7) * 256 + (cl & 127); bstr2 = 128; acol0 = nb * 256; }
+        else { brow0 = ct * 64; bstr2 = 32; acol0 = 0; }
+        const bf16_t* Ap = A + (size_t)(rt * 64 + fr) * lda + acol0 + 16 * fq;
+        const bf16_t* Bp = Bt + (size_t)(brow0 + fr) * K + 16 * fq;
+        f32x4 acc[4][4];
+#pragma unroll
+        for (int m = 0; m < 4; ++m)
+#pragma unroll
+            for (int n = 0; n < 4; ++n) acc[m][n] = (f32x4){0.f, 0.f, 0.f, 0.f};
+        bf16x8 a0[4][2], b0[4][2], a1[4][2], b1[4][2];
+#define SG_LOAD(a, b, ks) do { _Pragma("unroll") for (int m = 0; m < 4; ++m) { const bf16_t* p = Ap + (size_t)(16 * m) * lda + (ks) * 64; a[m][0] = *(const bf16x8*)p; a[m][1] = *(const bf16x8*)(p + 8); } \
+                               _Pragma("unroll") for (int n = 0; n < 4; ++n) { const bf16_t* p = Bp + (size_t)((n & 1) * 16 + (n >> 1) * bstr2) * K + (ks) * 64; b[n][0] = *(const bf16x8*)p; b[n][1] = *(const bf16x8*)(p + 8); } } while (0)
+#define SG_MMA(a, b) do { _Pragma("unroll") for (int m = 0; m < 4; ++m) _Pragma("unroll") for (int n = 0; n < 4; ++n) _Pragma("unroll") for (int h = 0; h < 2; ++h) \
+                               acc[m][n] = __builtin_amdgcn_mfma_f32_16x16x32_bf16(b[n][h], a[m][h], acc[m][n], 0, 0, 0); } while (0)
+        int ks = wid;
+        if (ks < nks) SG_LOAD(a0, b0, ks);
+        while (ks < nks) {
+            if (ks + 8 < nks) SG_LOAD(a1, b1, ks + 8);
+            SG_MMA(a0, b0);
+            ks += 8; if (ks >= nks) break;
+            if (ks + 8 < nks) SG_LOAD(a0, b0, ks + 8);
+            SG_MMA(a1, b1);
+            ks += 8;
+        }
+#undef SG_LOAD
+#undef SG_MMA
+        LAS float* myslot = (LAS float*)(lds + (wid & 3) * SLOT);
+        if (wid >= 4) {
+#pragma unroll
+            for (int m = 0; m < 4; ++m)
+#pragma unroll
+                for (int n = 0; n < 4; ++n) *(LAS f32x4*)(myslot + (16 * m + fr) * 68 + 16 * n + 4 * fq) = acc[m][n];
+        }
+        __syncthreads();
+        if (wid < 4) {
+#pragma unroll
+            for (int m = 0; m < 4; ++m)
+#pragma unroll
+                for (int n = 0; n < 4; ++n) acc[m][n] += *(const LAS f32x4*)(myslot + (16 * m + fr) * 68 + 16 * n + 4 * fq);
+        }
+        __syncthreads();
+        if (wid < 4) {
+#pragma unroll
+            for (int m = 0; m < 4; ++m)
+#pragma unroll
+                for (int n = 0; n < 4; ++n) *(LAS f32x4*)(myslot + (16 * m + fr) * 68 + 16 * n + 4 * fq) = acc[m][n];
+        }
+        __syncthreads();
+        {
+            const int row = tid >> 3, cg = tid & 7; const int c0 = Epi::PAIRED ? 4 * cg : 8 * cg, c1 = c0 + (Epi::PAIRED ? 32 : 4);
+            f32x4 v0 = (f32x4){0.f, 0.f, 0.f, 0.f}, v1 = v0;
+#pragma unroll
+            for (int s = 0; s < 4; ++s) { const LAS float* sl = (const LAS float*)(lds + s * SLOT) + row * 68; v0 += *(const LAS f32x4*)(sl + c0); v1 += *(const LAS f32x4*)(sl + c1); }
+            const int grow = row_base + rt * 64 + row;
+            if (Epi::PAIRED) E.small(grow, (ct >> 3) * 256 + (ct & 7) * 32 + c0, v0, v1); else E.small(grow, ct * 64 + c0, v0, v1);
+        }
+        __syncthreads();
+    }
+}
 }
 
 namespace att {
@@ -618,14 +740,15 @@
 #define HG ((bf16_t*)(args.ws + WS_CONV))
 #define BB ((float*)(args.ws + WS_B))
 #define QB ((bf16_t*)(args.ws + WS_Q))
+#define OB ((bf16_t*)(args.ws + WS_O))
 #define KF ((bf16_t*)(args.ws + WS_KF))
 #define VF ((bf16_t*)(args.ws + WS_VF))
 #define OUT (args.out)
     int ph = 0;
 #define PH_BEGIN if (ph >= lo && ph < hi) { int bx = blockIdx.x; asm volatile("" : "+s"(bx)); int tid = threadIdx.x; asm volatile("" : "+v"(tid)); const int lane = tid & 63; const int wave = __builtin_amdgcn_readfirstlane(tid >> 6); const int vcu = (G % 8 == 0) ? (bx % 8) * (G / 8) + bx / 8 : bx; const int gw = vcu * 8 + wave; (void)gw; (void)lane;
-#define PH_END   if (ph + 1 < hi) xcd_barrier(bar); } ++ph;
-
-    PH_BEGIN if (EN(0))
+#define PH_END   if (ph + 1 < hi) { xcd_barrier(bar); for (int xb_ = 0; xb_ < XBAR; ++xb_) xcd_barrier(bar); } } ++ph;
+
+    PH_BEGIN for (int rep_ = 0; rep_ < NREP(0); ++rep_, (rep_ < NREP(0) ? xcd_barrier(bar) : (void)0)) if (EN(0))
     {
         LAS float* scr = (LAS float*)(lds + wave * 16384);
         constexpr int NITEMS = (45 * 1024 * 1024 + 512 * 1024) / 2048;
@@ -669,11 +792,12 @@
             const bf16_t* resA; const bf16_t* resW; int resK;
             if (half == 0) {
                 if (kind == 0) {
-                    PH_BEGIN if (EN(1))
-                    { pg8::Gemm g{XN, WRGIN + (size_t)j * 2 * D * D, M, 2 * D, D, D, 1 << 20, 0}; pg8::StaticOrder S; S.init(M, 2 * D, G, bx);
-                      pg8::EpiRgIn E{GB, UB}; pg8::gemm_phase<pg8::EpiRgIn, true>(lds, g, S, E); }
+                    PH_BEGIN for (int rep_ = 0; rep_ < NREP(1); ++rep_, (rep_ < NREP(1) ? xcd_barrier(bar) : (void)0)) if (EN(1))
+                    { pg8::Gemm g{XN, WRGIN + (size_t)j * 2 * D * D, MP, 2 * D, D, D, 1 << 20, 0}; pg8::StaticOrder S; S.init(MP, 2 * D, G, bx);
+                      pg8::EpiRgIn E{GB, UB}; pg8::gemm_phase<pg8::EpiRgIn, true>(lds, g, S, E);
+                      pg8::sgemm_phase<pg8::EpiRgIn>(lds, XN + (size_t)MP * D, D, WRGIN + (size_t)j * 2 * D * D, D, 2 * D, MP, vcu, G, E); }
                     PH_END
-                    PH_BEGIN if (EN(2))
+                    PH_BEGIN for (int rep_ = 0; rep_ < NREP(2); ++rep_, (rep_ < NREP(2) ? xcd_barrier(bar) : (void)0)) if (EN(2))
                     {
                         const float* cw = args.in[I_RGCONVW] + (size_t)j * 4 * D; const float* cb = args.in[I_RGCONVB] + (size_t)j * D;
                         if (vcu == 0) for (int c = tid; c < D; c += 512) SP8[c] = 8.0f * log1pf(expf(-args.in[I_RGLAM][(size_t)j * D + c]));
@@ -695,11 +819,12 @@
                         }
                     }
                     PH_END
-                    PH_BEGIN if (EN(3))
-                    { pg8::Gemm g{CONVB, WRGGATE + (size_t)j * 2048 * 256, M, 2048, 256, D, 2, 256}; pg8::StaticOrder S; S.init(M, 2048, G, bx);
-                      pg8::EpiGates E{args.in[I_RGGATEB] + (size_t)j * 2048, SP8, CONVB, AB, BB}; pg8::gemm_phase<pg8::EpiGates, true>(lds, g, S, E); }
+                    PH_BEGIN for (int rep_ = 0; rep_ < NREP(3); ++rep_, (rep_ < NREP(3) ? xcd_barrier(bar) : (void)0)) if (EN(3))
+                    { pg8::Gemm g{CONVB, WRGGATE + (size_t)j * 2048 * 256, MP, 2048, 256, D, 2, 256}; pg8::StaticOrder S; S.init(MP, 2048, G, bx);
+                      pg8::EpiGates E{args.in[I_RGGATEB] + (size_t)j * 2048, SP8, CONVB, AB, BB}; pg8::gemm_phase<pg8::EpiGates, true>(lds, g, S, E);
+                      pg8::sgemm_phase<pg8::EpiGates>(lds, CONVB + (size_t)MP * D, D, WRGGATE + (size_t)j * 2048 * 256, 256, 2048, MP, vcu, G, E); }
                     PH_END
-                    PH_BEGIN if (EN(4))
+                    PH_BEGIN for (int rep_ = 0; rep_ < NREP(4); ++rep_, (rep_ < NREP(4) ? xcd_barrier(bar) : (void)0)) if (EN(4))
                     {
                         for (int it = bx; it < 272 * 2; it += G) { const int chunk = it >> 1, ch = (it & 1) * 512 + tid; const size_t base = (size_t)chunk * 64 * D + ch;
                             float P = 1.f, Sv = 0.f;
@@ -708,7 +833,7 @@
                             CHA[chunk * D + ch] = P; CHB[chunk * D + ch] = Sv; }
                     }
                     PH_END
-                    PH_BEGIN if (EN(5))
+                    PH_BEGIN for (int rep_ = 0; rep_ < NREP(5); ++rep_, (rep_ < NREP(5) ? xcd_barrier(bar) : (void)0)) if (EN(5))
                     {
                         for (int it = bx; it < 272 * 2; it += G) { const int chunk = it >> 1, ch = (it & 1) * 512 + tid; const size_t base = (size_t)chunk * 64 * D + ch;
                             float h; bool lastc; float* oh;
@@ -724,11 +849,12 @@
                     PH_END
                     resA = HG; resW = WRGOUT + (size_t)j * D * D; resK = D;
                 } else if (kind == 1) {
-                    PH_BEGIN if (EN(6))
-                    { pg8::Gemm g{XN, WSWAQKV, M, 1536, D, D, 1 << 20, 0}; pg8::StaticOrder S; S.init(M, 1536, G, bx);
-                      pg8::EpiSwaQkv E{QB, KSW, VSW, OUT + O_SWAK_P, OUT + O_SWAK_S, OUT + O_SWAV_P, OUT + O_SWAV_S}; pg8::gemm_phase<pg8::EpiSwaQkv, true>(lds, g, S, E); }
+                    PH_BEGIN for (int rep_ = 0; rep_ < NREP(6); ++rep_, (rep_ < NREP(6) ? xcd_barrier(bar) : (void)0)) if (EN(6))
+                    { pg8::Gemm g{XN, WSWAQKV, MP, 1536, D, D, 1 << 20, 0}; pg8::StaticOrder S; S.init(MP, 1536, G, bx);
+                      pg8::EpiSwaQkv E{QB, KSW, VSW, OUT + O_SWAK_P, OUT + O_SWAK_S, OUT + O_SWAV_P, OUT + O_SWAV_S}; pg8::gemm_phase<pg8::EpiSwaQkv, true>(lds, g, S, E);
+                      pg8::sgemm_phase<pg8::EpiSwaQkv>(lds, XN + (size_t)MP * D, D, WSWAQKV, D, 1536, MP, G - 1 - bx, G, E); }
                     PH_END
-                    PH_BEGIN if (EN(7))
+                    PH_BEGIN for (int rep_ = 0; rep_ < NREP(7); ++rep_, (rep_ < NREP(7) ? xcd_barrier(bar) : (void)0)) if (EN(7))
                     {
                         LAS float* tbl = (LAS float*)(lds + att::L_AUX);
                         for (int i = tid; i < 16 * 256; i += 512) { const int h = i >> 8, idx = i & 255; const int rel = idx - 191; const int n = rel < 0 ? -rel : rel;
@@ -742,18 +868,19 @@
                             else { const int us = u - 1024, b = us >> 2; kvh = us & 3; m0 = MP + b * 64; kr0 = MP + b * 192; t0 = 0; }
                             const int hd = kvh * 4 + (wave >> 1); const int mw = m0 + (wave & 1) * 32;
                             const float sink2 = args.in[I_SWASINK][hd] * LOG2E;
-                            att::attn_unit<1>(lds, QB + (size_t)mw * D + hd * 64, QB + (size_t)mw * D + hd * 64, D, KSW + (ptrdiff_t)kr0 * 256 + kvh * 64, VSW + (ptrdiff_t)kr0 * 256 + kvh * 64, 256,
+                            att::attn_unit<1>(lds, QB + (size_t)mw * D + hd * 64, OB + (size_t)mw * D + hd * 64, D, KSW + (ptrdiff_t)kr0 * 256 + kvh * 64, VSW + (ptrdiff_t)kr0 * 256 + kvh * 64, 256,
                                               t0, 3, true, (wave & 1) * 32, nullptr, 0, sink2, hd * 1024);
                         }
                     }
                     PH_END
-                    resA = QB; resW = WSWAOUT; resK = D;
+                    resA = OB; resW = WSWAOUT; resK = D;
                 } else {
-                    PH_BEGIN if (EN(8))
-                    { pg8::Gemm g{XN, WFOXIN, M, 3072, D, D, 1 << 20, 0}; pg8::StaticOrder S; S.init(M, 3072, G, bx);
-                      pg8::EpiFoxIn E{QB, KF, VF, OUT + O_FOXK, OUT + O_FOXV}; pg8::gemm_phase<pg8::EpiFoxIn, true>(lds, g, S, E); }
+                    PH_BEGIN for (int rep_ = 0; rep_ < NREP(8); ++rep_, (rep_ < NREP(8) ? xcd_barrier(bar) : (void)0)) if (EN(8))
+                    { pg8::Gemm g{XN, WFOXIN, MP, 3072, D, D, 1 << 20, 0}; pg8::StaticOrder S; S.init(MP, 3072, G, bx);
+                      pg8::EpiFoxIn E{QB, KF, VF, OUT + O_FOXK, OUT + O_FOXV}; pg8::gemm_phase<pg8::EpiFoxIn, true>(lds, g, S, E);
+                      pg8::sgemm_phase<pg8::EpiFoxIn>(lds, XN + (size_t)MP * D, D, WFOXIN, D, 3072, MP, vcu, G, E); }
                     PH_END
-                    PH_BEGIN if (EN(9))
+                    PH_BEGIN for (int rep_ = 0; rep_ < NREP(9); ++rep_, (rep_ < NREP(9) ? xcd_barrier(bar) : (void)0)) if (EN(9))
                     {
                         for (int s = gw; s < 64 + 256; s += NGW) {
                             if (s < 64) { const int b = s >> 4, h = s & 15; const float* src = LOGF + ((size_t)b * TP + 64 * lane) * NH + h;
@@ -775,34 +902,36 @@
                         }
                     }
                     PH_END
-                    PH_BEGIN if (EN(10))
+                    PH_BEGIN for (int rep_ = 0; rep_ < NREP(10); ++rep_, (rep_ < NREP(10) ? xcd_barrier(bar) : (void)0)) if (EN(10))
                     {
                         for (int i = 0; ; ++i) {
                             const int u = i * G + vcu; if (u >= 1024 + 256) break;
                             if (u < 1024) { const int uu = u & 255, ii = u >> 8, bh = uu >> 2, s0 = 2 * (uu & 3); const int qb = (ii == 0) ? s0 : (ii == 1) ? 15 - s0 : (ii == 2) ? s0 + 1 : 14 - s0;
                                 const int b = bh >> 4, h = bh & 15; const size_t mw = (size_t)b * TP + 256 * qb + 32 * wave;
-                                att::attn_unit<0>(lds, QB + mw * D + h * 64, QB + mw * D + h * 64, D, KF + (size_t)b * TP * D + h * 64, VF + (size_t)b * TP * D + h * 64, D,
+                                att::attn_unit<0>(lds, QB + mw * D + h * 64, OB + mw * D + h * 64, D, KF + (size_t)b * TP * D + h * 64, VF + (size_t)b * TP * D + h * 64, D,
                                                   0, 4 * qb + 4, true, 256 * qb + 32 * wave, CK2P + (size_t)bh * TP, 256 * (qb + 1), -INFINITY, 0); }
                             else { const int us = u - 1024, b = us >> 4, h = us & 15; const size_t mw = (size_t)MP + b * 64 + 32 * (wave & 1);
-                                att::attn_unit<0>(lds, QB + mw * D + h * 64, QB + mw * D + h * 64, D, KF + (size_t)(MP + b * 1088) * D + h * 64, VF + (size_t)(MP + b * 1088) * D + h * 64, D,
+                                att::attn_unit<0>(lds, QB + mw * D + h * 64, OB + mw * D + h * 64, D, KF + (size_t)(MP + b * 1088) * D + h * 64, VF + (size_t)(MP + b * 1088) * D + h * 64, D,
                                                   0, 17, wave < 2, PAST + 32 * wave, CK2S + (size_t)us * 1088, 1088, -INFINITY, 0); }
                         }
                     }
                     PH_END
-                    resA = QB; resW = WFOXOUT; resK = D;
+                    resA = OB; resW = WFOXOUT; resK = D;
                 }
             } else {
-                PH_BEGIN if (EN(11))
-                { pg8::Gemm g{XN, WUP + (size_t)layer * D * FF, M, FF, D, D, 1 << 20, 0}; pg8::StaticOrder S; S.init(M, FF, G, bx);
-                  pg8::EpiSqRelu E{HB}; pg8::gemm_phase<pg8::EpiSqRelu, true>(lds, g, S, E); }
+                PH_BEGIN for (int rep_ = 0; rep_ < NREP(11); ++rep_, (rep_ < NREP(11) ? xcd_barrier(bar) : (void)0)) if (EN(11))
+                { pg8::Gemm g{XN, WUP + (size_t)layer * D * FF, MP, FF, D, D, 1 << 20, 0}; pg8::StaticOrder S; S.init(MP, FF, G, bx);
+                  pg8::EpiSqRelu E{HB}; pg8::gemm_phase<pg8::EpiSqRelu, true>(lds, g, S, E);
+                  pg8::sgemm_phase<pg8::EpiSqRelu>(lds, XN + (size_t)MP * D, D, WUP + (size_t)layer * D * FF, D, FF, MP, vcu, G, E); }
                 PH_END
                 resA = HB; resW = WDOWN + (size_t)layer * D * FF; resK = FF;
             }
-            PH_BEGIN if (EN(12))
-            { pg8::Gemm g{resA, resW, M, D, resK, resK, 1 << 20, 0}; pg8::StaticOrder S; S.init(M, D, G, bx);
-              pg8::EpiResid E{X}; pg8::gemm_phase<pg8::EpiResid, true>(lds, g, S, E); }
+            PH_BEGIN for (int rep_ = 0; rep_ < NREP(12); ++rep_, (rep_ < NREP(12) ? xcd_barrier(bar) : (void)0)) if (EN(12))
+            { pg8::Gemm g{resA, resW, MP, D, resK, resK, 1 << 20, 0}; pg8::StaticOrder S; S.init(MP, D, G, bx);
+              pg8::EpiResid E{X}; pg8::gemm_phase<pg8::EpiResid, true>(lds, g, S, E);
+              pg8::sgemm_phase<pg8::EpiResid>(lds, resA + (size_t)MP * resK, resK, resW, resK, D, MP, vcu, G, E); }
             PH_END
-            PH_BEGIN if (EN(13))
+            PH_BEGIN for (int rep_ = 0; rep_ < NREP(13); ++rep_, (rep_ < NREP(13) ? xcd_barrier(bar) : (void)0)) if (EN(13))
             {
                 const float* lg = args.in[I_LNG] + (size_t)(layer * 2 + half) * D; const float* lb = args.in[I_LNB] + (size_t)(layer * 2 + half) * D;
                 const bool fox_next = (layer == 1 && half == 1);
```

New measurement: 3.495 ms. -3.4%, faster.
